# Kernel optimization log

Hardware: AMD Instinct MI355X
Metric: run time of the kernel (lower is better)

## Reference

```python
"""Hybrid autoregressive decoder trunk (DEPTH layers).

Each layer (pre-RMSNorm before every sub-layer, plain residual adds):
  1. h += 1/2 * SwiGLU_1(norm(h))                        (macaron first half-step)
  2. h += W_out [ S5-SSM group | Diff-attention group ]   (parallel head groups reading one
     normalised input through ONE combined input projection; outputs concatenated)
  3. h += CrossAttn(norm(h), norm(mem))                   (4 heads into 256 memory tokens)
  4. h += 1/2 * SwiGLU_2(norm(h))                        (macaron second half-step)
final RMSNorm.

Inputs: x (BATCH, SEQ, D_MODEL), mem (BATCH, MEM_LEN, D_MODEL), per-layer parameters stacked
along a leading DEPTH axis, one T5 relative-bias table (NUM_BUCKETS, DIFF_HEADS) shared by all layers.
Output: (BATCH, SEQ, D_MODEL).
"""
import math
import jax, jax.numpy as jnp
from jax import lax


D_MODEL = 1024
BATCH = 4
SEQ = 8192
DEPTH = 2

MEM_LEN = 256
SSM_WIDTH = D_MODEL // 2
SSM_GROUP = 16
SSM_GROUPS = SSM_WIDTH // SSM_GROUP
SSM_STATE = 64
DIFF_WIDTH = D_MODEL - SSM_WIDTH
DIFF_HEADS = 4
DIFF_V_DIM = DIFF_WIDTH // DIFF_HEADS
DIFF_QK_DIM = DIFF_V_DIM // 2
MIX_WIDTH = SSM_WIDTH + DIFF_WIDTH
IN_PROJ_WIDTH = SSM_WIDTH + 3 * DIFF_WIDTH
XATTN_HEADS = 4
XATTN_HEAD_DIM = D_MODEL // XATTN_HEADS
D_FF = ((8 * D_MODEL // 3 + 127) // 128) * 128
NUM_BUCKETS = 32
MAX_DISTANCE = 128
Q_BLOCK = 128
EPS = 1e-6


def rms_norm(x, gain):
    x32 = x.astype(jnp.float32)
    y = x32 * lax.rsqrt(jnp.mean(x32 * x32, axis=-1, keepdims=True) + EPS)
    return (y * gain.astype(jnp.float32)).astype(x.dtype)


def swiglu(x, w_gate, w_up, w_down):
    return (jax.nn.silu(x @ w_gate) * (x @ w_up)) @ w_down


def rel_bucket(rel):
    """T5 unidirectional bucket of distance rel = q_pos - k_pos (negative -> bucket 0, masked later)."""
    n = jnp.maximum(rel, 0)
    max_exact = NUM_BUCKETS // 2
    n_f = jnp.maximum(n, 1).astype(jnp.float32)
    large = max_exact + (jnp.log(n_f / max_exact) / math.log(MAX_DISTANCE / max_exact)
                         * (NUM_BUCKETS - max_exact)).astype(jnp.int32)
    large = jnp.minimum(large, NUM_BUCKETS - 1)
    return jnp.where(n < max_exact, n, large)


def s5_scan(u, lam_re, lam_im, b_re, b_im, c_re, c_im, d, log_dt):
    """u: (B, L, G, H) real. Complex diagonal state (G, P) per group, ZOH discretisation.
    Returns Re(C state) + D * u, shape (B, L, G, H), float32."""
    f32 = jnp.float32
    u32 = u.astype(f32)
    lam = lax.complex(jnp.minimum(lam_re.astype(f32), -1e-4), lam_im.astype(f32))
    dt = jnp.exp(log_dt.astype(f32))[:, None]
    lam_bar = jnp.exp(lam * dt)
    b = lax.complex(b_re.astype(f32), b_im.astype(f32))
    b_bar = ((lam_bar - 1.0) / lam)[:, :, None] * b
    bu = jnp.einsum('gph,blgh->blgp', b_bar, u32.astype(jnp.complex64))
    a = jnp.broadcast_to(lam_bar, (1, u.shape[1]) + lam_bar.shape)

    def combine(e_i, e_j):
        a_i, b_i = e_i
        a_j, b_j = e_j
        return a_j * a_i, a_j * b_i + b_j

    _, states = lax.associative_scan(combine, (a, bu), axis=1)
    c = lax.complex(c_re.astype(f32), c_im.astype(f32))
    return jnp.real(jnp.einsum('ghp,blgp->blgh', c, states)) + d.astype(f32) * u32


def diff_attention(q, k, v, lam, rel_bias):
    """Causal differential attention swept over 128-query blocks.
    q, k: (B, L, H, 2, dqk); v: (B, L, H, dv); lam scalar; rel_bias (NUM_BUCKETS, H)."""
    f32 = jnp.float32
    B, L = q.shape[0], q.shape[1]
    nb = L // Q_BLOCK
    scale = DIFF_QK_DIM ** -0.5
    k32 = k.astype(f32)
    v32 = v.astype(f32)
    q_blocks = q.astype(f32).reshape(B, nb, Q_BLOCK, DIFF_HEADS, 2, DIFF_QK_DIM).transpose(1, 0, 2, 3, 4, 5)
    starts = jnp.arange(nb, dtype=jnp.int32) * Q_BLOCK
    k_pos = jnp.arange(L, dtype=jnp.int32)
    table = rel_bias.astype(f32)

    def block(args):
        qb, start = args
        rel = (start + jnp.arange(Q_BLOCK, dtype=jnp.int32))[:, None] - k_pos[None, :]
        bias = table[rel_bucket(rel)].transpose(2, 0, 1)
        s = jnp.einsum('bqhmd,bkhmd->bhmqk', qb, k32) * scale + bias[None, :, None]
        s = jnp.where(rel >= 0, s, -jnp.inf)
        p = jax.nn.softmax(s, axis=-1)
        a = p[:, :, 0] - lam * p[:, :, 1]
        return jnp.einsum('bhqk,bkhe->bqhe', a, v32)

    out = lax.map(block, (q_blocks, starts))
    return out.transpose(1, 0, 2, 3, 4).reshape(B, L, DIFF_HEADS, DIFF_V_DIM)


def hybrid_mixer(u, w_in, lam_re, lam_im, b_re, b_im, c_re, c_im, d, log_dt, w_glu, b_glu,
                 ssm_out_norm, lq1, lk1, lq2, lk2, subln, w_out, rel_bias, lam_init):
    f32 = jnp.float32
    B, L, _ = u.shape
    z = u @ w_in
    o0 = SSM_WIDTH
    ssm_in = z[..., :o0].reshape(B, L, SSM_GROUPS, SSM_GROUP)
    q = z[..., o0:o0 + DIFF_WIDTH].reshape(B, L, DIFF_HEADS, 2, DIFF_QK_DIM)
    k = z[..., o0 + DIFF_WIDTH:o0 + 2 * DIFF_WIDTH].reshape(B, L, DIFF_HEADS, 2, DIFF_QK_DIM)
    v = z[..., o0 + 2 * DIFF_WIDTH:].reshape(B, L, DIFF_HEADS, DIFF_V_DIM)

    y = s5_scan(ssm_in, lam_re, lam_im, b_re, b_im, c_re, c_im, d, log_dt).reshape(B, L, SSM_WIDTH)
    y = jax.nn.gelu(y).astype(u.dtype) @ w_glu + b_glu
    y_val, y_gate = jnp.split(y, 2, axis=-1)
    y_ssm = rms_norm(y_val * jax.nn.sigmoid(y_gate), ssm_out_norm)

    lam = (jnp.exp(jnp.sum(lq1.astype(f32) * lk1.astype(f32)))
           - jnp.exp(jnp.sum(lq2.astype(f32) * lk2.astype(f32))) + lam_init)
    o = diff_attention(q, k, v, lam, rel_bias)
    o = rms_norm(o, subln) * (1.0 - lam_init)
    y_attn = o.reshape(B, L, DIFF_WIDTH).astype(u.dtype)

    return jnp.concatenate([y_ssm.astype(u.dtype), y_attn], axis=-1) @ w_out


def memory_cross_attention(hq, m, wq, wkv, wo):
    f32 = jnp.float32
    B, L, _ = hq.shape
    q = (hq @ wq).reshape(B, L, XATTN_HEADS, XATTN_HEAD_DIM)
    kv = (m @ wkv).reshape(B, m.shape[1], 2, XATTN_HEADS, XATTN_HEAD_DIM)
    s = jnp.einsum('bqhd,bkhd->bhqk', q.astype(f32), kv[:, :, 0].astype(f32)) * XATTN_HEAD_DIM ** -0.5
    p = jax.nn.softmax(s, axis=-1)
    o = jnp.einsum('bhqk,bkhd->bqhd', p, kv[:, :, 1].astype(f32)).astype(hq.dtype)
    return o.reshape(B, L, D_MODEL) @ wo


def setup_inputs(seed: int = 0) -> dict:
    key = jax.random.key(seed)
    ks = jax.random.split(key, 40)
    f32 = jnp.float32

    def nrm(k, shape, scale):
        return jax.random.normal(k, shape, f32) * scale

    def gain(k, shape):
        return 1.0 + 0.01 * jax.random.normal(k, shape, f32)

    Lr, D, F, G, P, H = DEPTH, D_MODEL, D_FF, SSM_GROUPS, SSM_STATE, SSM_GROUP
    lam_im0 = jnp.broadcast_to(math.pi * jnp.arange(P, dtype=f32), (Lr, G, P))
    return {
        "x": nrm(ks[0], (BATCH, SEQ, D), 1.0),
        "mem": nrm(ks[1], (BATCH, MEM_LEN, D), 1.0),
        "rel_bias": nrm(ks[2], (NUM_BUCKETS, DIFF_HEADS), 0.5),
        "ffn1_norm": gain(ks[3], (Lr, D)),
        "ffn1_w_gate": nrm(ks[4], (Lr, D, F), D ** -0.5),
        "ffn1_w_up": nrm(ks[5], (Lr, D, F), D ** -0.5),
        "ffn1_w_down": nrm(ks[6], (Lr, F, D), F ** -0.5),
        "mix_norm": gain(ks[7], (Lr, D)),
        "w_in": nrm(ks[8], (Lr, D, IN_PROJ_WIDTH), D ** -0.5),
        "ssm_lambda_re": -0.5 + 0.01 * jax.random.normal(ks[9], (Lr, G, P), f32),
        "ssm_lambda_im": lam_im0 + 0.01 * jax.random.normal(ks[10], (Lr, G, P), f32),
        "ssm_b_re": nrm(ks[11], (Lr, G, P, H), (2.0 * H) ** -0.5),
        "ssm_b_im": nrm(ks[12], (Lr, G, P, H), (2.0 * H) ** -0.5),
        "ssm_c_re": nrm(ks[13], (Lr, G, H, P), (2.0 * P) ** -0.5),
        "ssm_c_im": nrm(ks[14], (Lr, G, H, P), (2.0 * P) ** -0.5),
        "ssm_d": nrm(ks[15], (Lr, G, H), 1.0),
        "ssm_log_dt": jax.random.uniform(ks[16], (Lr, G), f32, math.log(1e-3), math.log(1e-1)),
        "ssm_w_glu": nrm(ks[17], (Lr, SSM_WIDTH, 2 * SSM_WIDTH), SSM_WIDTH ** -0.5),
        "ssm_b_glu": nrm(ks[18], (Lr, 2 * SSM_WIDTH), 0.01),
        "ssm_out_norm": gain(ks[19], (Lr, SSM_WIDTH)),
        "diff_lambda_q1": nrm(ks[20], (Lr, DIFF_QK_DIM), 0.1),
        "diff_lambda_k1": nrm(ks[21], (Lr, DIFF_QK_DIM), 0.1),
        "diff_lambda_q2": nrm(ks[22], (Lr, DIFF_QK_DIM), 0.1),
        "diff_lambda_k2": nrm(ks[23], (Lr, DIFF_QK_DIM), 0.1),
        "diff_subln": gain(ks[24], (Lr, DIFF_V_DIM)),
        "w_out": nrm(ks[25], (Lr, MIX_WIDTH, D), MIX_WIDTH ** -0.5),
        "xattn_norm": gain(ks[26], (Lr, D)),
        "mem_norm": gain(ks[27], (Lr, D)),
        "xattn_wq": nrm(ks[28], (Lr, D, D), D ** -0.5),
        "xattn_wkv": nrm(ks[29], (Lr, D, 2 * D), D ** -0.5),
        "xattn_wo": nrm(ks[30], (Lr, D, D), D ** -0.5),
        "ffn2_norm": gain(ks[31], (Lr, D)),
        "ffn2_w_gate": nrm(ks[32], (Lr, D, F), D ** -0.5),
        "ffn2_w_up": nrm(ks[33], (Lr, D, F), D ** -0.5),
        "ffn2_w_down": nrm(ks[34], (Lr, F, D), F ** -0.5),
        "final_norm": gain(ks[35], (D,)),
    }


def reference(x, mem, rel_bias, ffn1_norm, ffn1_w_gate, ffn1_w_up, ffn1_w_down, mix_norm, w_in,
              ssm_lambda_re, ssm_lambda_im, ssm_b_re, ssm_b_im, ssm_c_re, ssm_c_im, ssm_d,
              ssm_log_dt, ssm_w_glu, ssm_b_glu, ssm_out_norm, diff_lambda_q1, diff_lambda_k1,
              diff_lambda_q2, diff_lambda_k2, diff_subln, w_out, xattn_norm, mem_norm, xattn_wq,
              xattn_wkv, xattn_wo, ffn2_norm, ffn2_w_gate, ffn2_w_up, ffn2_w_down, final_norm):
    h = x
    for l in range(DEPTH):
        lam_init = 0.8 - 0.6 * math.exp(-0.3 * l)
        h = h + 0.5 * swiglu(rms_norm(h, ffn1_norm[l]), ffn1_w_gate[l], ffn1_w_up[l], ffn1_w_down[l])
        h = h + hybrid_mixer(rms_norm(h, mix_norm[l]), w_in[l], ssm_lambda_re[l], ssm_lambda_im[l],
                             ssm_b_re[l], ssm_b_im[l], ssm_c_re[l], ssm_c_im[l], ssm_d[l],
                             ssm_log_dt[l], ssm_w_glu[l], ssm_b_glu[l], ssm_out_norm[l],
                             diff_lambda_q1[l], diff_lambda_k1[l], diff_lambda_q2[l],
                             diff_lambda_k2[l], diff_subln[l], w_out[l], rel_bias, lam_init)
        h = h + memory_cross_attention(rms_norm(h, xattn_norm[l]), rms_norm(mem, mem_norm[l]),
                                       xattn_wq[l], xattn_wkv[l], xattn_wo[l])
        h = h + 0.5 * swiglu(rms_norm(h, ffn2_norm[l]), ffn2_w_gate[l], ffn2_w_up[l], ffn2_w_down[l])
    return rms_norm(h, final_norm)
```

## Files before the change

kernel.hip:

```cpp
#include <hip/hip_runtime.h>
#include <hip/hip_cooperative_groups.h>
#include <cstdio>
#include <cstdint>
namespace cg = cooperative_groups;

#define LAS __attribute__((address_space(3)))
typedef unsigned short bf16_t;
typedef short bf16x8 __attribute__((ext_vector_type(8)));
typedef float f32x4 __attribute__((ext_vector_type(4)));
typedef float f32x2 __attribute__((ext_vector_type(2)));
typedef unsigned u32x4 __attribute__((ext_vector_type(4)));
typedef unsigned u32x2 __attribute__((ext_vector_type(2)));
typedef __bf16 bf16x2_t __attribute__((ext_vector_type(2)));

#ifndef PROBE
#define PROBE 0
#endif
#ifndef DEBUG_CHECK
#define DEBUG_CHECK 0
#endif

constexpr int D = 1024, BATCH = 4, SEQ = 8192, T = BATCH * SEQ, DEPTH = 2, MEM = 256, FF = 2816;
constexpr int SSMW = 512, NG = 32, NP = 64, CH = 32  , NCH = SEQ / CH  , UPW = 640  ;
constexpr float EPS = 1e-6f, LOG2E = 1.4426950408889634f;

constexpr size_t MiB = 1u << 20;
constexpr size_t WS_CTL = 0;
constexpr size_t WS_SS = 466 * MiB;
constexpr size_t WS_SSM_SS = WS_SS + 9 * (size_t)T * 64;
constexpr size_t WS_SMALL = 3 * MiB;
constexpr size_t WS_MEMN = 4 * MiB;
constexpr size_t WS_KX = 8 * MiB;
constexpr size_t WS_VXT = 12 * MiB;
constexpr size_t WS_W = 16 * MiB, W_LAYER = 76 * MiB;
constexpr size_t W_GU1 = 0, W_D1 = 11 * MiB, W_GU2 = 16 * MiB + MiB / 2, W_D2 = 27 * MiB + MiB / 2, W_IN = 33 * MiB, W_GLU = 37 * MiB, W_OUT = 38 * MiB,
                 W_Q = 40 * MiB, W_KV = 42 * MiB, W_O = 46 * MiB, W_BM = 48 * MiB, W_MT = 56 * MiB;
constexpr size_t WS_HB = WS_W + 2 * W_LAYER;
constexpr size_t WS_AR = WS_HB + 64 * MiB;
constexpr size_t AR_UP = 0, AR_Q = 40 * MiB, AR_K = 72 * MiB, AR_VT = 104 * MiB, AR_Y = 136 * MiB, AR_MIX = 168 * MiB;
constexpr size_t AR_QX = 0, AR_P = 64 * MiB, AR_OX = 128 * MiB, AR_HID = 0;
constexpr size_t WS_END = WS_SSM_SS + 2 * (size_t)T * 64;

constexpr int LDS_BYTES = 147456;
constexpr int LDS_RED = 131072; constexpr int LDS_XB = 131072 + 8192;

struct Args { const float* in[36]; float* out; unsigned char* ws; };
typedef const __attribute__((address_space(4))) Args* KArgsP;
#define KARGS() ({ KArgsP _p = (KArgsP)__builtin_amdgcn_kernarg_segment_ptr(); asm volatile("" : "+s"(_p)); _p; })

__device__ __forceinline__ unsigned cvtpk(float lo, float hi) { f32x2 v = {lo, hi}; bf16x2_t b = __builtin_convertvector(v, bf16x2_t); return __builtin_bit_cast(unsigned, b); }
__device__ __forceinline__ float bf2f(bf16_t x) { return __uint_as_float((unsigned)x << 16); }
__device__ __forceinline__ float wave_sum(float v) {
#pragma unroll
    for (int o = 1; o < 64; o <<= 1) v += __shfl_xor(v, o);
    return v;
}
__device__ __forceinline__ float fq_sum(float v) { v += __shfl_xor(v, 16); v += __shfl_xor(v, 32); return v; }
__device__ __forceinline__ float max3f(float a, float b, float c) { float r; asm("v_max3_f32 %0, %1, %2, %3" : "=v"(r) : "v"(a), "v"(b), "v"(c)); return r; }
__device__ __forceinline__ float max2f(float a, float b) { float r; asm("v_max_f32_e32 %0, %1, %2" : "=v"(r) : "v"(a), "v"(b)); return r; }
__device__ __forceinline__ float xl_max(float v) {
    u32x2 r = __builtin_amdgcn_permlane32_swap(__float_as_uint(v), __float_as_uint(v), false, false); v = max2f(__uint_as_float(r[0]), __uint_as_float(r[1]));
    r = __builtin_amdgcn_permlane16_swap(__float_as_uint(v), __float_as_uint(v), false, false); return max2f(__uint_as_float(r[0]), __uint_as_float(r[1]));
}
__device__ __forceinline__ float fq_max(float v) { v = fmaxf(v, __shfl_xor(v, 16)); v = fmaxf(v, __shfl_xor(v, 32)); return v; }
__device__ __forceinline__ u32x4 pack8(f32x4 a, f32x4 b) { u32x4 w; w.x = cvtpk(a[0], a[1]); w.y = cvtpk(a[2], a[3]); w.z = cvtpk(b[0], b[1]); w.w = cvtpk(b[2], b[3]); return w; }
__device__ __forceinline__ float fast_exp2(float x) { return __builtin_amdgcn_exp2f(x); }
__device__ __forceinline__ float fast_rcp(float x) { return __builtin_amdgcn_rcpf(x); }
__device__ __forceinline__ float sigmoidf_(float x) { return fast_rcp(1.f + fast_exp2(-x * LOG2E)); }


__device__ __forceinline__ float ss_sum16(const float* ss16, int row) {
    const f32x4* p = (const f32x4*)(ss16 + (size_t)row * 16); const f32x4 a = p[0], b = p[1], c = p[2], d = p[3];
    return (((a[0] + a[1]) + (a[2] + a[3])) + ((b[0] + b[1]) + (b[2] + b[3]))) + (((c[0] + c[1]) + (c[2] + c[3])) + ((d[0] + d[1]) + (d[2] + d[3])));
}
#define XB_TMO      128
#define XB_XCNT(j)  (256  + 64 * (j))
#define XB_XSUB(j)  (1280 + 64 * (j))
#define XB_XGEN(j)  (2304 + 64 * (j))
#define XB_TOP      3328
#define XB_TOPGEN   3392
#define XCD_BAR_WORDS 3456
#define XB_SPIN_CAP (1u << 22)
__device__ __forceinline__ unsigned xb_ld(unsigned* p)              { return __hip_atomic_load(p, __ATOMIC_RELAXED, __HIP_MEMORY_SCOPE_AGENT); }
__device__ __forceinline__ unsigned xb_add(unsigned* p, unsigned v) { return __hip_atomic_fetch_add(p, v, __ATOMIC_RELAXED, __HIP_MEMORY_SCOPE_AGENT); }
__device__ __forceinline__ unsigned xb_xcc_id() { return (unsigned)__builtin_amdgcn_s_getreg((3 << 11) | 20) & 0xFu; }
#define XB_SPIN(cond, bar) do { unsigned _sp = 0; while (cond) { __builtin_amdgcn_s_sleep(1); \
    if ((++_sp & 255u) == 0u) { if (xb_ld(&(bar)[XB_TMO])) break; if (_sp > XB_SPIN_CAP) { atomicAdd(&(bar)[XB_TMO], 1u); break; } } } } while (0)
struct XcdBarrier { unsigned* bar; unsigned x; volatile LAS unsigned* st; };
__device__ __forceinline__ XcdBarrier xcd_barrier_post(unsigned* bar, volatile LAS unsigned* st) {
    XcdBarrier b; b.bar = bar; b.x = xb_xcc_id(); b.st = st;
    if (threadIdx.x == 0) (void)xb_add(&bar[XB_XCNT(b.x)], 1u);
    return b;
}
__device__ __forceinline__ void xcd_barrier_complete(unsigned* bar, unsigned x, unsigned& nloc, unsigned& nx) {
    const unsigned G = gridDim.x * gridDim.y * gridDim.z;
    unsigned sum, cnt, mine, sp = 0u;
    for (;;) {
        sum = 0u; cnt = 0u; mine = 0u;
#pragma unroll
        for (unsigned j = 0; j < 16; ++j) { const unsigned c = xb_ld(&bar[XB_XCNT(j)]); sum += c; cnt += (c > 0u) ? 1u : 0u; mine = (j == x) ? c : mine; }
        if (sum == G) break;
        __builtin_amdgcn_s_sleep(1);
        if ((++sp & 255u) == 0u) { if (xb_ld(&bar[XB_TMO])) break; if (sp > XB_SPIN_CAP) { atomicAdd(&bar[XB_TMO], 1u); break; } }
    }
    nloc = mine > 0u ? mine : 1u; nx = cnt > 0u ? cnt : 1u;
}
__device__ __forceinline__ void xcd_barrier(const XcdBarrier& b) {
    asm volatile("s_waitcnt vmcnt(0)" ::: "memory");
    __syncthreads();
    if (threadIdx.x == 0) {
        unsigned* bar = b.bar;
        __builtin_amdgcn_s_waitcnt(0);
        unsigned nloc = b.st[0], nx = b.st[1];
        if (nloc == 0u) { xcd_barrier_complete(bar, b.x, nloc, nx); b.st[0] = nloc; b.st[1] = nx; }
        const unsigned old = xb_add(&bar[XB_XSUB(b.x)], 1u);
        const unsigned gen = old / nloc;
        if (old + 1u == (gen + 1u) * nloc) {
            __builtin_amdgcn_fence(__ATOMIC_RELEASE, "agent");
            asm volatile("s_waitcnt vmcnt(0)" ::: "memory");
            const unsigned og = xb_add(&bar[XB_TOP], 1u);
            const unsigned tg = og / nx;
            if (og + 1u == (tg + 1u) * nx) xb_add(&bar[XB_TOPGEN], 1u);
            else XB_SPIN(xb_ld(&bar[XB_TOPGEN]) == tg, bar);
            __builtin_amdgcn_fence(__ATOMIC_ACQUIRE, "agent");
            xb_add(&bar[XB_XGEN(b.x)], 1u);
            asm volatile("s_waitcnt vmcnt(0)" ::: "memory");
        } else {
            XB_SPIN(xb_ld(&bar[XB_XGEN(b.x)]) == gen, bar);
            __builtin_amdgcn_fence(__ATOMIC_ACQUIRE, "agent");
            asm volatile("s_waitcnt vmcnt(0)" ::: "memory");
        }
    }
    __syncthreads();
}

constexpr int BM = 256, BK = 64, HALF = 128, HTB = HALF * BK * 2, NXCD = 8, WGM = 8;
__host__ __device__ __forceinline__ int lds_byte(int r, int c) { const int st = (r >> 4) * 2 + (c >> 5), rr = r & 15, cc = c & 31, ob = rr * 64 + cc * 2; return st * 1024 + (ob ^ (((ob >> 9) & 1) << 5)); }
__host__ __device__ __forceinline__ void stage_rc(int b, int& R, int& C) { const int st = b / 1024, sb = b % 1024, swz = sb ^ (((sb >> 9) & 1) << 5); R = (st >> 1) * 16 + swz / 64; C = (st & 1) * 32 + (swz % 64) / 2; }
__host__ __device__ __forceinline__ int perm32(int rho) { const int n = rho >> 4, i = rho & 15; return 8 * (i >> 2) + 4 * n + (i & 3); }

struct Unit { int pm, pn, bz; unsigned a_off, b_off; };

struct StdSched {
    int nM, nN, nwg, G, c, lda, ldb;
    __device__ void init(int M, int N, int G_, int c_, int lda_, int ldb_) { nM = M / BM; nN = N / BM; nwg = nM * nN; G = G_; c = c_; lda = lda_; ldb = ldb_; }
    __device__ bool next(int i, Unit& u) const {
        const long L = (long)i * G + c; if (L >= nwg) return false;
        int wgid = (int)L; { const int q = nwg / NXCD, r = nwg % NXCD, xcd = wgid % NXCD, off = wgid / NXCD; wgid = (xcd < r ? xcd * (q + 1) : r * (q + 1) + (xcd - r) * q) + off; }
        const int nig = WGM * nN, gid = wgid / nig, fm = gid * WGM, gsz = (nM - fm) < WGM ? (nM - fm) : WGM;
        u.pm = fm + ((wgid % nig) % gsz); u.pn = (wgid % nig) / gsz; u.bz = 0;
        u.a_off = (unsigned)(u.pm * BM) * (unsigned)lda; u.b_off = (unsigned)(u.pn * BM) * (unsigned)ldb; return true;
    }
};
struct Ssm1Sched {
    int c;
    __device__ bool next(int i, Unit& u) const {
        if (i > 0 || c >= BATCH * NG) return false;
        u.pm = 0; u.pn = 0; u.bz = c; u.a_off = (unsigned)c * NCH * UPW; u.b_off = (unsigned)(c & 31) * 256 * 512; return true;
    }
};
struct WkvSched {
    int G, c;
    __device__ bool next(int i, Unit& u) const {
        if (c < 128) return false;
        const int L = (c - 128) + i * (G - 128); if (L >= 64) return false;
        const int layer = L >> 5, rem = L & 31; u.pm = rem >> 3; u.pn = rem & 7; u.bz = layer;
        u.a_off = (unsigned)layer * 1024 * 1024 + (unsigned)u.pm * 256 * 1024; u.b_off = (unsigned)layer * (unsigned)(W_LAYER / 2) + (unsigned)u.pn * 256 * 1024; return true;
    }
};
struct Ssm2Sched {
    int G, c;
    __device__ bool next(int i, Unit& u) const {
        const int L = c + i * G; if (L >= 2 * BATCH * NG) return false;
        u.bz = L >> 1; u.pn = L & 1; u.pm = 0; u.a_off = (unsigned)u.bz * NCH * UPW; u.b_off = ((unsigned)(u.bz & 31) * 512 + (unsigned)u.pn * 256) * UPW; return true;
    }
};
struct XaSched {
    int G, c; unsigned bs_b, bs_h;
    __device__ bool next(int i, Unit& u) const {
        const int L = c + i * G; if (L >= 512) return false;
        const int bh = L >> 5; u.pm = L & 31; u.pn = 0; u.bz = bh; const int b = bh >> 2, h = bh & 3;
        u.a_off = ((unsigned)(b * SEQ + u.pm * 256)) * 1024 + h * 256; u.b_off = (unsigned)b * bs_b + (unsigned)h * bs_h; return true;
    }
};

template <class Epi, class Sched, bool ALIGN_EPI>
__device__ __forceinline__ void gemm_phase(LAS unsigned char* lds, const bf16_t* Ab, const bf16_t* Bb, int lda, int ldb, int K, const Sched& S, Epi& E) {
    int tid = threadIdx.x; asm volatile("" : "+v"(tid));
    const int wid = __builtin_amdgcn_readfirstlane(tid >> 6), lane = tid & 63, wr = wid >> 2, wc = wid & 3, fr = lane & 15, fq = lane >> 4;
    const int nt = K / BK;
    unsigned voffA[2], voffB[2]; int aoff, boff;
#define PG8_LANEOFFS(tt) do { _Pragma("unroll") for (int i = 0; i < 2; ++i) { int R, C; stage_rc((tt) * 16 + i * 8192, R, C); const int Rb = (R & ~31) + perm32(R & 31); \
        voffA[i] = (unsigned)(R * lda + C) * 2u; voffB[i] = (unsigned)(Rb * ldb + C) * 2u; } \
        aoff = lds_byte(wr * 64 + ((tt) & 15), (((tt) >> 4) & 3) * 8); boff = lds_byte(wc * 32 + ((tt) & 15), (((tt) >> 4) & 3) * 8); } while (0)
    PG8_LANEOFFS(tid);
    const unsigned kstep = (unsigned)(BK * 2);
    const unsigned hstepA = (unsigned)HALF * lda * 2, hstepB = (unsigned)HALF * ldb * 2;
    const unsigned ldsw = (unsigned)wid * 1024u;
#define PG8_SA(b, h) (((b) * 2 + (h)) * HTB)
#define PG8_SB(b, h) ((4 + (b) * 2 + (h)) * HTB)
#define PG8_STAGE(bufoff, gbase, voff) do { _Pragma("unroll") for (int _i = 0; _i < 2; ++_i) \
        __builtin_amdgcn_global_load_lds((const unsigned*)((const char*)(gbase) + (voff)[_i]), (LAS unsigned*)(lds + (bufoff) + ldsw + _i * 8192), 16, 0, 0); } while (0)
#define PG8_LDA(dst, b, h) do { _Pragma("unroll") for (int m = 0; m < 4; ++m) _Pragma("unroll") for (int k = 0; k < 2; ++k) dst[m][k] = *(const LAS bf16x8*)(lds + PG8_SA(b, h) + aoff + m * 2048 + k * 1024); } while (0)
#define PG8_LDB(dst, b, h) do { _Pragma("unroll") for (int n = 0; n < 2; ++n) _Pragma("unroll") for (int k = 0; k < 2; ++k) dst[n][k] = *(const LAS bf16x8*)(lds + PG8_SB(b, h) + boff + n * 2048 + k * 1024); } while (0)
#define PG8_MMA(ai, bj, At, Bt) do { __builtin_amdgcn_s_setprio(1); _Pragma("unroll") for (int m = 0; m < 4; ++m) _Pragma("unroll") for (int n = 0; n < 2; ++n) _Pragma("unroll") for (int k = 0; k < 2; ++k) \
        acc[ai][bj][m][n] = __builtin_amdgcn_mfma_f32_16x16x32_bf16(Bt[n][k], At[m][k], acc[ai][bj][m][n], 0, 0, 0); __builtin_amdgcn_s_setprio(0); } while (0)
#define PG8_WAIT_V(n) asm volatile("s_waitcnt vmcnt(" #n ")" ::: "memory")
#define PG8_WAIT_L(n) asm volatile("s_waitcnt lgkmcnt(" #n ")" ::: "memory")
#define PG8_BAR __builtin_amdgcn_s_barrier()
#define PG8_SCHED __builtin_amdgcn_sched_barrier(0)
    Unit cur, nxt; int ui = 0;
    if (!S.next(0, cur)) return;
    f32x4 acc[2][2][4][2];
#pragma unroll
    for (int a = 0; a < 2; ++a)
#pragma unroll
        for (int b = 0; b < 2; ++b)
#pragma unroll
            for (int m = 0; m < 4; ++m)
#pragma unroll
                for (int n = 0; n < 2; ++n) acc[a][b][m][n] = (f32x4){0.f, 0.f, 0.f, 0.f};
    bf16x8 At[4][2], B0[2][2], B1[2][2];
    const char* cA = (const char*)(Ab + cur.a_off); const char* cB = (const char*)(Bb + cur.b_off);
    PG8_STAGE(PG8_SB(0, 0), cB, voffB); PG8_STAGE(PG8_SB(0, 1), cB + hstepB, voffB); PG8_STAGE(PG8_SA(0, 0), cA, voffA); PG8_STAGE(PG8_SA(0, 1), cA + hstepA, voffA);
    if (wr == 1) PG8_BAR;
    PG8_WAIT_V(2); PG8_BAR;
    PG8_STAGE(PG8_SB(1, 0), cB + kstep, voffB); PG8_STAGE(PG8_SA(1, 0), cA + kstep, voffA); PG8_STAGE(PG8_SB(1, 1), cB + hstepB + kstep, voffB);
    PG8_WAIT_V(6); PG8_BAR;
    for (;;) {
        const bool has_next = S.next(ui + 1, nxt);
        const char* nA = has_next ? (const char*)(Ab + nxt.a_off) : cA; const char* nB = has_next ? (const char*)(Bb + nxt.b_off) : cB;
        for (int t = 0; t < nt; t += 2) {
            const bool last = (t == nt - 2);
            const char* a1 = cA + (unsigned)(t + 1) * kstep;
            const char* a2 = last ? nA : cA + (unsigned)(t + 2) * kstep; const char* b2 = last ? nB : cB + (unsigned)(t + 2) * kstep;
            const char* a3 = a2 + kstep; const char* b3 = b2 + kstep;
            PG8_LDB(B0, 0, 0); PG8_LDB(B1, 0, 1); PG8_SCHED; PG8_LDA(At, 0, 0); PG8_STAGE(PG8_SA(1, 1), a1 + hstepA, voffA);
            PG8_WAIT_V(8); PG8_WAIT_L(0); PG8_BAR; PG8_MMA(0, 0, At, B0); PG8_MMA(0, 1, At, B1); PG8_BAR; PG8_SCHED;
            PG8_LDA(At, 0, 1); PG8_STAGE(PG8_SB(0, 0), b2, voffB); PG8_STAGE(PG8_SB(0, 1), b2 + hstepB, voffB); PG8_STAGE(PG8_SA(0, 0), a2, voffA);
            PG8_WAIT_V(8); PG8_WAIT_L(0); PG8_BAR; PG8_MMA(1, 0, At, B0); PG8_MMA(1, 1, At, B1); PG8_BAR; PG8_SCHED;
            PG8_LDB(B0, 1, 0); PG8_LDB(B1, 1, 1); PG8_SCHED; PG8_LDA(At, 1, 0); PG8_STAGE(PG8_SA(0, 1), a2 + hstepA, voffA);
            PG8_WAIT_V(8); PG8_WAIT_L(0); PG8_BAR; PG8_MMA(0, 0, At, B0); PG8_MMA(0, 1, At, B1); PG8_BAR; PG8_SCHED;
            PG8_LDA(At, 1, 1); PG8_STAGE(PG8_SB(1, 0), b3, voffB); PG8_STAGE(PG8_SB(1, 1), b3 + hstepB, voffB); PG8_STAGE(PG8_SA(1, 0), a3, voffA);
            PG8_WAIT_V(8); PG8_WAIT_L(0); PG8_BAR; PG8_MMA(1, 0, At, B0); PG8_MMA(1, 1, At, B1); PG8_BAR; PG8_SCHED;
        }
        if constexpr (ALIGN_EPI) { if (wr == 0) PG8_BAR; }
        if constexpr (!Epi::AFTER_DRAIN) { int t2 = threadIdx.x; asm volatile("" : "+v"(t2)); E(acc, cur, wr, wc, t2 & 15, (t2 >> 4) & 3); }
        if (!has_next) break;
#pragma unroll
        for (int a = 0; a < 2; ++a)
#pragma unroll
            for (int b = 0; b < 2; ++b)
#pragma unroll
                for (int m = 0; m < 4; ++m)
#pragma unroll
                    for (int n = 0; n < 2; ++n) acc[a][b][m][n] = (f32x4){0.f, 0.f, 0.f, 0.f};
        cur = nxt; cA = nA; cB = nB; ++ui;
        { int t3 = threadIdx.x; asm volatile("" : "+v"(t3)); PG8_LANEOFFS(t3); }
        if constexpr (ALIGN_EPI) { if (wr == 1) PG8_BAR; }
    }
    PG8_WAIT_V(0);
    if constexpr (!ALIGN_EPI) { if (wr == 0) PG8_BAR; }
    PG8_BAR;
    if constexpr (Epi::AFTER_DRAIN) { E.fused(acc, cur, wr, wc, fr, fq, lds, wid, lane); }
#undef PG8_LANEOFFS
#undef PG8_SA
#undef PG8_SB
#undef PG8_STAGE
#undef PG8_LDA
#undef PG8_LDB
#undef PG8_MMA
#undef PG8_WAIT_V
#undef PG8_WAIT_L
#undef PG8_BAR
#undef PG8_SCHED
}

typedef f32x4 (&AccRef)[2][2][4][2];

struct EpiFfnUp {
    static constexpr bool AFTER_DRAIN = false;
    bf16_t* H; const float* ss;
    __device__ __forceinline__ void operator()(AccRef acc, const Unit& u, int wr, int wc, int fr, int fq) const {
#pragma unroll
        for (int ai = 0; ai < 2; ++ai)
#pragma unroll
            for (int m = 0; m < 4; ++m) {
                const int row = u.pm * 256 + ai * 128 + wr * 64 + m * 16 + fr;
                const float rs = rsqrtf(ss_sum16(ss, row) * (1.f / D) + EPS);
                f32x4 o[2];
#pragma unroll
                for (int n = 0; n < 2; ++n)
#pragma unroll
                    for (int j = 0; j < 4; ++j) { const float g = acc[ai][0][m][n][j] * rs, up = acc[ai][1][m][n][j] * rs; o[n][j] = g * sigmoidf_(g) * up; }
                *(u32x4*)(H + (size_t)row * FF + u.pn * 128 + wc * 32 + 8 * fq) = pack8(o[0], o[1]);
            }
    }
};
struct EpiResid {
    static constexpr bool AFTER_DRAIN = false;
    bf16_t* hb; float* ssn; float scale;
    __device__ __forceinline__ void operator()(AccRef acc, const Unit& u, int wr, int wc, int fr, int fq) const {
#pragma unroll
        for (int ai = 0; ai < 2; ++ai)
#pragma unroll
            for (int m = 0; m < 4; ++m) {
                const int row = u.pm * 256 + ai * 128 + wr * 64 + m * 16 + fr; float part = 0.f;
#pragma unroll
                for (int bj = 0; bj < 2; ++bj) {
                    const size_t idx = (size_t)row * D + u.pn * 256 + bj * 128 + wc * 32 + 8 * fq;
                    const u32x4 ow = *(const u32x4*)(hb + idx);
                    f32x4 v0, v1;
                    v0[0] = __uint_as_float(ow.x << 16); v0[1] = __uint_as_float(ow.x & 0xffff0000u); v0[2] = __uint_as_float(ow.y << 16); v0[3] = __uint_as_float(ow.y & 0xffff0000u);
                    v1[0] = __uint_as_float(ow.z << 16); v1[1] = __uint_as_float(ow.z & 0xffff0000u); v1[2] = __uint_as_float(ow.w << 16); v1[3] = __uint_as_float(ow.w & 0xffff0000u);
                    v0 = v0 + acc[ai][bj][m][0] * scale; v1 = v1 + acc[ai][bj][m][1] * scale;
                    *(u32x4*)(hb + idx) = pack8(v0, v1);
                    part += (v0[0] * v0[0] + v0[1] * v0[1]) + (v0[2] * v0[2] + v0[3] * v0[3]) + (v1[0] * v1[0] + v1[1] * v1[1]) + (v1[2] * v1[2] + v1[3] * v1[3]);
                }
                part = fq_sum(part);
                if (fq == 0) ssn[(size_t)row * 16 + u.pn * 4 + wc] = part;
            }
    }
};
struct EpiWin {
    static constexpr bool AFTER_DRAIN = false;
    unsigned char* arp; const float* ss;
    __device__ __forceinline__ void operator()(AccRef acc, const Unit& u, int wr, int wc, int fr, int fq) const {
        bf16_t* up = (bf16_t*)(arp + AR_UP); bf16_t* qb = (bf16_t*)(arp + AR_Q); bf16_t* kb = (bf16_t*)(arp + AR_K); bf16_t* vt = (bf16_t*)(arp + AR_VT);
        const int sel = u.pn >> 1;
#pragma unroll
        for (int ai = 0; ai < 2; ++ai)
#pragma unroll
            for (int m = 0; m < 4; ++m) {
                const int row = u.pm * 256 + ai * 128 + wr * 64 + m * 16 + fr;
                float rs = rsqrtf(ss_sum16(ss, row) * (1.f / D) + EPS);
                if (sel == 1) rs *= 0.125f * LOG2E;
                const int b = row >> 13, t = row & (SEQ - 1);
#pragma unroll
                for (int bj = 0; bj < 2; ++bj) {
                    const int c = (u.pn & 1) * 256 + bj * 128 + wc * 32 + 8 * fq;
                    const f32x4 v0 = acc[ai][bj][m][0] * rs, v1 = acc[ai][bj][m][1] * rs;
                    if (sel == 0) { const int g = c >> 4, hi0 = c & 15;
                        *(u32x4*)(up + ((size_t)((b * NG + g) * NCH + (t >> 5))) * UPW + (t & 31) * 16 + hi0) = pack8(v0, v1);
                    } else if (sel == 1) { *(u32x4*)(qb + (size_t)row * 512 + c) = pack8(v0, v1);
                    } else if (sel == 2) { *(u32x4*)(kb + (size_t)row * 512 + c) = pack8(v0, v1);
                    } else { const int h = c >> 7, dv = c & 127; bf16_t* p = vt + ((size_t)((b * 4 + h) * 128 + dv)) * SEQ + t;
                        const u32x4 w = pack8(v0, v1);
                        p[0] = (bf16_t)(w.x & 0xffff); p[SEQ] = (bf16_t)(w.x >> 16); p[2 * SEQ] = (bf16_t)(w.y & 0xffff); p[3 * SEQ] = (bf16_t)(w.y >> 16);
                        p[4 * SEQ] = (bf16_t)(w.z & 0xffff); p[5 * SEQ] = (bf16_t)(w.z >> 16); p[6 * SEQ] = (bf16_t)(w.w & 0xffff); p[7 * SEQ] = (bf16_t)(w.w >> 16);
                    }
                }
            }
    }
};
__device__ __forceinline__ float gelu_tanh(float x) { const float z = 0.7978845608028654f * (x + 0.044715f * x * x * x); return x * fast_rcp(1.f + fast_exp2(-2.f * LOG2E * z)); }
struct EpiSsm2 {
    static constexpr bool AFTER_DRAIN = false;
    bf16_t* yb;
    __device__ __forceinline__ void operator()(AccRef acc, const Unit& u, int wr, int wc, int fr, int fq) const {
        const int b = u.bz >> 5, g = u.bz & 31;
#pragma unroll
        for (int ai = 0; ai < 2; ++ai)
#pragma unroll
            for (int m = 0; m < 4; ++m) {
                const int ch = ai * 128 + wr * 64 + m * 16 + fr;
#pragma unroll
                for (int bj = 0; bj < 2; ++bj) {
                    const int cc = u.pn * 256 + bj * 128 + wc * 32 + 8 * fq, t = cc >> 4, ho0 = cc & 15;
                    f32x4 v0, v1;
#pragma unroll
                    for (int j = 0; j < 4; ++j) { v0[j] = gelu_tanh(acc[ai][bj][m][0][j]); v1[j] = gelu_tanh(acc[ai][bj][m][1][j]); }
                    *(u32x4*)(yb + ((size_t)(b * SEQ + ch * CH + t)) * 512 + g * 16 + ho0) = pack8(v0, v1);
                }
            }
    }
};
struct EpiGlu {
    static constexpr bool AFTER_DRAIN = false;
    bf16_t* mix; const float* bglu; float* ssq;
    __device__ __forceinline__ void operator()(AccRef acc, const Unit& u, int wr, int wc, int fr, int fq) const {
        const int c0 = u.pn * 128 + wc * 32 + 8 * fq;
        const f32x4 bv0 = *(const f32x4*)(bglu + c0), bv1 = *(const f32x4*)(bglu + c0 + 4), bg0 = *(const f32x4*)(bglu + 512 + c0), bg1 = *(const f32x4*)(bglu + 512 + c0 + 4);
#pragma unroll
        for (int ai = 0; ai < 2; ++ai)
#pragma unroll
            for (int m = 0; m < 4; ++m) {
                const int row = u.pm * 256 + ai * 128 + wr * 64 + m * 16 + fr;
                f32x4 o0, o1; float part = 0.f;
#pragma unroll
                for (int j = 0; j < 4; ++j) {
                    o0[j] = (acc[ai][0][m][0][j] + bv0[j]) * sigmoidf_(acc[ai][1][m][0][j] + bg0[j]);
                    o1[j] = (acc[ai][0][m][1][j] + bv1[j]) * sigmoidf_(acc[ai][1][m][1][j] + bg1[j]);
                    part += o0[j] * o0[j] + o1[j] * o1[j];
                }
                *(u32x4*)(mix + (size_t)row * D + c0) = pack8(o0, o1);
                part = fq_sum(part);
                if (fq == 0) ssq[(size_t)row * 16 + u.pn * 4 + wc] = part;
            }
    }
};
struct EpiWq {
    static constexpr bool AFTER_DRAIN = false;
    bf16_t* O; const float* ss; float mul;
    __device__ __forceinline__ void operator()(AccRef acc, const Unit& u, int wr, int wc, int fr, int fq) const {
#pragma unroll
        for (int ai = 0; ai < 2; ++ai)
#pragma unroll
            for (int m = 0; m < 4; ++m) {
                const int row = u.pm * 256 + ai * 128 + wr * 64 + m * 16 + fr;
                const float rs = rsqrtf(ss_sum16(ss, row) * (1.f / D) + EPS) * mul;
#pragma unroll
                for (int bj = 0; bj < 2; ++bj)
                    *(u32x4*)(O + (size_t)row * D + u.pn * 256 + bj * 128 + wc * 32 + 8 * fq) = pack8(acc[ai][bj][m][0] * rs, acc[ai][bj][m][1] * rs);
            }
    }
};
struct EpiWkv {
    static constexpr bool AFTER_DRAIN = false;
    bf16_t *kx, *vxt;
    __device__ __forceinline__ void operator()(AccRef acc, const Unit& u, int wr, int wc, int fr, int fq) const {
        const size_t lo = (size_t)u.bz * 1024 * 1024;
#pragma unroll
        for (int ai = 0; ai < 2; ++ai)
#pragma unroll
            for (int m = 0; m < 4; ++m) {
                const int row = u.pm * 256 + ai * 128 + wr * 64 + m * 16 + fr;
#pragma unroll
                for (int bj = 0; bj < 2; ++bj) {
                    const int col = u.pn * 256 + bj * 128 + wc * 32 + 8 * fq;
                    const u32x4 w = pack8(acc[ai][bj][m][0], acc[ai][bj][m][1]);
                    if (u.pn < 4) *(u32x4*)(kx + lo + (size_t)row * 1024 + col) = w;
                    else { const int c2 = col - 1024, h = c2 >> 8, d = c2 & 255, b = row >> 8, mm = row & 255;
                        bf16_t* p = vxt + lo + ((size_t)((b * 4 + h) * 256 + d)) * 256 + mm;
                        p[0] = (bf16_t)(w.x & 0xffff); p[256] = (bf16_t)(w.x >> 16); p[512] = (bf16_t)(w.y & 0xffff); p[768] = (bf16_t)(w.y >> 16);
                        p[1024] = (bf16_t)(w.z & 0xffff); p[1280] = (bf16_t)(w.z >> 16); p[1536] = (bf16_t)(w.w & 0xffff); p[1792] = (bf16_t)(w.w >> 16); }
                }
            }
    }
};
struct EpiSoftmax {
    static constexpr bool AFTER_DRAIN = false;
    bf16_t* P; LAS float* red;
    __device__ __forceinline__ void operator()(AccRef acc, const Unit& u, int wr, int wc, int fr, int fq) const {
        const int b = u.bz >> 2, h = u.bz & 3;
        float mx[2][4];
#pragma unroll
        for (int ai = 0; ai < 2; ++ai)
#pragma unroll
            for (int m = 0; m < 4; ++m) {
                float v = -INFINITY;
#pragma unroll
                for (int bj = 0; bj < 2; ++bj)
#pragma unroll
                    for (int n = 0; n < 2; ++n)
#pragma unroll
                        for (int j = 0; j < 4; ++j) v = fmaxf(v, acc[ai][bj][m][n][j]);
                v = fq_max(v);
                const int rl = ai * 128 + wr * 64 + m * 16 + fr;
                if (fq == 0) red[rl * 4 + wc] = v;
            }
        asm volatile("s_waitcnt lgkmcnt(0)" ::: "memory"); __builtin_amdgcn_s_barrier(); asm volatile("" ::: "memory");
#pragma unroll
        for (int ai = 0; ai < 2; ++ai)
#pragma unroll
            for (int m = 0; m < 4; ++m) {
                const int rl = ai * 128 + wr * 64 + m * 16 + fr;
                const f32x4 r4 = *(const LAS f32x4*)(red + rl * 4);
                const float M = fmaxf(fmaxf(r4[0], r4[1]), fmaxf(r4[2], r4[3]));
                float s = 0.f;
#pragma unroll
                for (int bj = 0; bj < 2; ++bj)
#pragma unroll
                    for (int n = 0; n < 2; ++n)
#pragma unroll
                        for (int j = 0; j < 4; ++j) { const float p = fast_exp2(acc[ai][bj][m][n][j] - M); acc[ai][bj][m][n][j] = p; s += p; }
                s = fq_sum(s);
                if (fq == 0) red[1024 + rl * 4 + wc] = s;
            }
        asm volatile("s_waitcnt lgkmcnt(0)" ::: "memory"); __builtin_amdgcn_s_barrier(); asm volatile("" ::: "memory");
#pragma unroll
        for (int ai = 0; ai < 2; ++ai)
#pragma unroll
            for (int m = 0; m < 4; ++m) {
                const int rl = ai * 128 + wr * 64 + m * 16 + fr;
                const f32x4 r4 = *(const LAS f32x4*)(red + 1024 + rl * 4);
                const float inv = 1.f / ((r4[0] + r4[1]) + (r4[2] + r4[3]));
                const size_t row = (size_t)b * SEQ + u.pm * 256 + rl;
#pragma unroll
                for (int bj = 0; bj < 2; ++bj)
                    *(u32x4*)(P + row * D + h * 256 + bj * 128 + wc * 32 + 8 * fq) = pack8(acc[ai][bj][m][0] * inv, acc[ai][bj][m][1] * inv);
            }
    }
};
struct EpiNull {
    static constexpr bool AFTER_DRAIN = false;
    float* sink;
    __device__ __forceinline__ void operator()(AccRef acc, const Unit& u, int wr, int wc, int fr, int fq) const {
        float t = 0.f;
#pragma unroll
        for (int ai = 0; ai < 2; ++ai)
#pragma unroll
            for (int bj = 0; bj < 2; ++bj)
#pragma unroll
                for (int m = 0; m < 4; ++m)
#pragma unroll
                    for (int n = 0; n < 2; ++n) t += acc[ai][bj][m][n][0] + acc[ai][bj][m][n][1] + acc[ai][bj][m][n][2] + acc[ai][bj][m][n][3];
        if (t == 12345.678f) sink[u.pm] = t;
    }
};
struct EpiPV {
    static constexpr bool AFTER_DRAIN = false;
    bf16_t* O;
    __device__ __forceinline__ void operator()(AccRef acc, const Unit& u, int wr, int wc, int fr, int fq) const {
        const int b = u.bz >> 2, h = u.bz & 3;
#pragma unroll
        for (int ai = 0; ai < 2; ++ai)
#pragma unroll
            for (int m = 0; m < 4; ++m) {
                const size_t row = (size_t)b * SEQ + u.pm * 256 + ai * 128 + wr * 64 + m * 16 + fr;
#pragma unroll
                for (int bj = 0; bj < 2; ++bj)
                    *(u32x4*)(O + row * D + h * 256 + bj * 128 + wc * 32 + 8 * fq) = pack8(acc[ai][bj][m][0], acc[ai][bj][m][1]);
            }
    }
};
struct EpiSsm1 {
    static constexpr bool AFTER_DRAIN = true;
    bf16_t* up; const float *lam_re, *lam_im, *log_dt;
    __device__ __forceinline__ void operator()(AccRef, const Unit&, int, int, int, int) const {}
    __device__ __forceinline__ void fused(AccRef acc, const Unit& u, int wr, int wc, int fr, int fq, LAS unsigned char* lds, int wid, int lane) const {
        LAS float* L = (LAS float*)lds;
#pragma unroll
        for (int ai = 0; ai < 2; ++ai)
#pragma unroll
            for (int m = 0; m < 4; ++m) {
                const int rl = ai * 128 + wr * 64 + m * 16 + fr;
#pragma unroll
                for (int n = 0; n < 2; ++n) { const int col = wc * 32 + 8 * fq + 4 * n; *(LAS f32x4*)(L + rl * 128 + (col ^ ((rl & 15) << 3))) = acc[ai][0][m][n]; }
            }
        __syncthreads();
        if (wid == 0) {
            const int g = u.bz & 31, p = lane;
            const float dt = expf(log_dt[g]) * (float)CH;
            const float lr = fminf(lam_re[g * NP + p], -1e-4f), li = lam_im[g * NP + p];
            const float mag = expf(lr * dt); float sn, cs; sincosf(li * dt, &sn, &cs);
            const float ar = mag * cs, aim = mag * sn;
            float xr = 0.f, xi = 0.f;
            unsigned* dst = (unsigned*)(up + (size_t)u.bz * NCH * UPW + 512) + p;
            for (int c = 0; c < NCH; ++c) {
                dst[(size_t)c * (UPW / 2)] = cvtpk(xr, xi);
                const f32x2 l2 = *(const LAS f32x2*)(L + c * 128 + ((2 * p) ^ ((c & 15) << 3)));
                const float nr = ar * xr - aim * xi + l2[0], ni = ar * xi + aim * xr + l2[1];
                xr = nr; xi = ni;
            }
        }
        __syncthreads();
    }
};

struct GainSpec { const float* g1; const float* g2; float g2s; };
__device__ __forceinline__ float gain_of(const GainSpec& gs, int k) {
    if (!gs.g1) return 1.f;
    if (gs.g2 && k >= 512) return gs.g2[(k - 512) & 127] * gs.g2s;
    return gs.g1[k];
}
__device__ __forceinline__ void transpose_item(const float* W, int K, int N, bf16_t* WT, bool il, int nh, int hb, const GainSpec gs, LAS float* scr, int item, int lane) {
    const int nblk = N / 32, kb = item / nblk, nb = item % nblk, k0 = 64 * kb, n0 = 32 * nb;
    float tv[32];
#pragma unroll
    for (int i = 0; i < 32; ++i) { const int kk = 2 * i + (lane >> 5); tv[i] = W[(size_t)(k0 + kk) * N + n0 + (lane & 31)]; }
#pragma unroll
    for (int i = 0; i < 32; ++i) { const int kk = 2 * i + (lane >> 5); scr[kk * 33 + (lane & 31)] = tv[i] * gain_of(gs, k0 + kk); }
    asm volatile("s_waitcnt lgkmcnt(0)" ::: "memory");
    const int c = lane & 7;
#pragma unroll
    for (int j = 0; j < 4; ++j) { const int n = (lane >> 3) + 8 * j; const LAS float* s = scr + (8 * c) * 33 + n;
        u32x4 o; o.x = cvtpk(s[0 * 33], s[1 * 33]); o.y = cvtpk(s[2 * 33], s[3 * 33]); o.z = cvtpk(s[4 * 33], s[5 * 33]); o.w = cvtpk(s[6 * 33], s[7 * 33]);
        int row = n0 + n; if (il) { const int jj = row % nh, half = hb + row / nh; row = (jj >> 7) * 256 + half * 128 + (jj & 127); }
        *(u32x4*)(WT + (size_t)row * K + k0 + 8 * c) = o; }
    asm volatile("s_waitcnt lgkmcnt(0)" ::: "memory");
}

__device__ __forceinline__ void ssm_matrices(KArgsP a, int l, int g, LAS unsigned char* lds, bf16_t* Bm, bf16_t* Mt) {
    int tid = threadIdx.x; asm volatile("" : "+v"(tid));
    LAS f32x2* lamtab = (LAS f32x2*)lds;
    LAS f32x2* cc = (LAS f32x2*)(lds + 16896);
    LAS f32x2* bb = (LAS f32x2*)(lds + 16896 + 8192);
    LAS float* Kt = (LAS float*)(lds + 16896 + 16384);
    const float* lam_re = a->in[9] + (size_t)(l * NG + g) * NP; const float* lam_im = a->in[10] + (size_t)(l * NG + g) * NP;
    const float* b_re = a->in[11] + (size_t)(l * NG + g) * NP * 16; const float* b_im = a->in[12] + (size_t)(l * NG + g) * NP * 16;
    const float* c_re = a->in[13] + (size_t)(l * NG + g) * 16 * NP; const float* c_im = a->in[14] + (size_t)(l * NG + g) * 16 * NP;
    const float* dd = a->in[15] + (size_t)(l * NG + g) * 16;
    const float dt = expf(a->in[16][l * NG + g]);
    for (int idx = tid; idx < 33 * 64; idx += 512) { const int tau = idx >> 6, p = idx & 63;
        const float lr = fminf(lam_re[p], -1e-4f), li = lam_im[p]; const float zr = lr * dt * (float)tau, zi = li * dt * (float)tau;
        const float mag = expf(zr); float sn, cs; sincosf(zi, &sn, &cs); lamtab[idx] = (f32x2){mag * cs, mag * sn}; }
    for (int idx = tid; idx < 1024; idx += 512) {
        cc[idx] = (f32x2){c_re[idx], c_im[idx]};
        const int p = idx >> 4;
        const float lr = fminf(lam_re[p], -1e-4f), li = lam_im[p]; const float mag = expf(lr * dt); float sn, cs; sincosf(li * dt, &sn, &cs);
        const float ar = mag * cs - 1.f, ai = mag * sn, den = 1.f / (lr * lr + li * li);
        const float qr = (ar * lr + ai * li) * den, qi = (ai * lr - ar * li) * den;
        const float br = b_re[idx], bi = b_im[idx];
        bb[idx] = (f32x2){qr * br - qi * bi, qr * bi + qi * br};
    }
    __syncthreads();
    for (int idx = tid; idx < 32 * 256; idx += 512) { const int tau = idx >> 8, ho = (idx >> 4) & 15, hi = idx & 15; float s = 0.f;
        for (int p = 0; p < NP; ++p) { const f32x2 c = cc[ho * 64 + p], lm = lamtab[tau * 64 + p], b = bb[p * 16 + hi];
            const float wr_ = c[0] * lm[0] - c[1] * lm[1], wi_ = c[0] * lm[1] + c[1] * lm[0]; s += wr_ * b[0] - wi_ * b[1]; }
        if (tau == 0 && ho == hi) s += dd[ho];
        Kt[idx] = s; }
    __syncthreads();
    for (int ch = tid; ch < 512 * 80; ch += 512) { const int n = ch / 80, kc = ch % 80, t = n >> 4, ho = n & 15, k0 = kc * 8; float v[8];
        if (k0 < 512) { const int s = k0 >> 4, hi0 = k0 & 15;
#pragma unroll
            for (int j = 0; j < 8; ++j) v[j] = (s <= t) ? Kt[(t - s) * 256 + ho * 16 + hi0 + j] : 0.f;
        } else { const int p0 = (k0 - 512) >> 1;
#pragma unroll
            for (int j = 0; j < 4; ++j) { const f32x2 c = cc[ho * 64 + p0 + j], lm = lamtab[(t + 1) * 64 + p0 + j];
                v[2 * j] = c[0] * lm[0] - c[1] * lm[1]; v[2 * j + 1] = -(c[0] * lm[1] + c[1] * lm[0]); } }
        u32x4 o; o.x = cvtpk(v[0], v[1]); o.y = cvtpk(v[2], v[3]); o.z = cvtpk(v[4], v[5]); o.w = cvtpk(v[6], v[7]);
        *(u32x4*)(Mt + (size_t)n * UPW + k0) = o; }
    for (int ch = tid; ch < 256 * 64; ch += 512) { const int n = ch >> 6, k0 = (ch & 63) * 8; float v[8];
        if (n < 128) { const int p = n >> 1, ri = n & 1, s = k0 >> 4, hi0 = k0 & 15; const f32x2 lm = lamtab[(CH - 1 - s) * 64 + p];
#pragma unroll
            for (int j = 0; j < 8; ++j) { const f32x2 b = bb[p * 16 + hi0 + j]; v[j] = ri ? (lm[0] * b[1] + lm[1] * b[0]) : (lm[0] * b[0] - lm[1] * b[1]); }
        } else {
#pragma unroll
            for (int j = 0; j < 8; ++j) v[j] = 0.f; }
        u32x4 o; o.x = cvtpk(v[0], v[1]); o.y = cvtpk(v[2], v[3]); o.z = cvtpk(v[4], v[5]); o.w = cvtpk(v[6], v[7]);
        *(u32x4*)(Bm + (size_t)n * 512 + k0) = o; }
    __syncthreads();
}

__device__ __forceinline__ void prologue(KArgsP a, LAS unsigned char* lds, int G) {
    unsigned char* ws = a->ws;
    int tid = threadIdx.x; asm volatile("" : "+v"(tid));
    const int lane = tid & 63, wave = tid >> 6, bid = blockIdx.x;
    for (int it = bid; it < DEPTH * NG; it += G) { const int l = it >> 5, g = it & 31;
        ssm_matrices(a, l, g, lds, (bf16_t*)(ws + WS_W + l * W_LAYER + W_BM) + (size_t)g * 256 * 512, (bf16_t*)(ws + WS_W + l * W_LAYER + W_MT) + (size_t)g * 512 * UPW); }
    if (bid == 0) {
        float* sm = (float*)(ws + WS_SMALL);
        if (tid < 128) { const int l = tid >> 6, i = tid & 63;
            const float d1 = wave_sum(a->in[20][l * 64 + i] * a->in[21][l * 64 + i]), d2 = wave_sum(a->in[22][l * 64 + i] * a->in[23][l * 64 + i]);
            if (i == 0) sm[l] = expf(d1) - expf(d2) + (0.8f - 0.6f * expf(-0.3f * (float)l)); }
        for (int idx = tid; idx < 4 * 132; idx += 512) { const int h = idx / 132, n = idx % 132; int bk;
            if (n < 16) bk = n; else { const float nf = (float)n; int lg = 16 + (int)(logf(nf / 16.f) / 2.0794415416798357f * 16.f); bk = lg < 31 ? lg : 31; }
            sm[16 + idx] = a->in[2][bk * 4 + h] * LOG2E; }
    }
    { LAS float* scr = (LAS float*)(lds + wave * 16384);
      const int gw = bid * 8 + wave, NGW = G * 8;
      const int nssm = (G > DEPTH * NG) ? DEPTH * NG : 0;
      for (int it = (bid - nssm) * 8 + wave; bid >= nssm && it < DEPTH * 12288; it += (G - nssm) * 8) {
          const int l = it / 12288; int r = it % 12288; unsigned char* wl = ws + WS_W + l * W_LAYER;
          const GainSpec none{nullptr, nullptr, 0.f};
          if (r < 1408) { transpose_item(a->in[4] + (size_t)l * D * FF, D, FF, (bf16_t*)(wl + W_GU1), true, FF, 0, GainSpec{a->in[3] + l * D, nullptr, 0.f}, scr, r, lane); continue; } r -= 1408;
          if (r < 1408) { transpose_item(a->in[5] + (size_t)l * D * FF, D, FF, (bf16_t*)(wl + W_GU1), true, FF, 1, GainSpec{a->in[3] + l * D, nullptr, 0.f}, scr, r, lane); continue; } r -= 1408;
          if (r < 1408) { transpose_item(a->in[6] + (size_t)l * FF * D, FF, D, (bf16_t*)(wl + W_D1), false, 1, 0, none, scr, r, lane); continue; } r -= 1408;
          if (r < 1408) { transpose_item(a->in[32] + (size_t)l * D * FF, D, FF, (bf16_t*)(wl + W_GU2), true, FF, 0, GainSpec{a->in[31] + l * D, nullptr, 0.f}, scr, r, lane); continue; } r -= 1408;
          if (r < 1408) { transpose_item(a->in[33] + (size_t)l * D * FF, D, FF, (bf16_t*)(wl + W_GU2), true, FF, 1, GainSpec{a->in[31] + l * D, nullptr, 0.f}, scr, r, lane); continue; } r -= 1408;
          if (r < 1408) { transpose_item(a->in[34] + (size_t)l * FF * D, FF, D, (bf16_t*)(wl + W_D2), false, 1, 0, none, scr, r, lane); continue; } r -= 1408;
          if (r < 1024) { transpose_item(a->in[8] + (size_t)l * D * 2048, D, 2048, (bf16_t*)(wl + W_IN), false, 1, 0, GainSpec{a->in[7] + l * D, nullptr, 0.f}, scr, r, lane); continue; } r -= 1024;
          if (r < 256) { transpose_item(a->in[17] + (size_t)l * 512 * 1024, 512, 1024, (bf16_t*)(wl + W_GLU), true, 512, 0, none, scr, r, lane); continue; } r -= 256;
          if (r < 512) { transpose_item(a->in[25] + (size_t)l * D * D, D, D, (bf16_t*)(wl + W_OUT), false, 1, 0, GainSpec{a->in[19] + l * 512, a->in[24] + l * 128, 1.f - (0.8f - 0.6f * expf(-0.3f * (float)l))}, scr, r, lane); continue; } r -= 512;
          if (r < 512) { transpose_item(a->in[28] + (size_t)l * D * D, D, D, (bf16_t*)(wl + W_Q), false, 1, 0, GainSpec{a->in[26] + l * D, nullptr, 0.f}, scr, r, lane); continue; } r -= 512;
          if (r < 1024) { transpose_item(a->in[29] + (size_t)l * D * 2048, D, 2048, (bf16_t*)(wl + W_KV), false, 1, 0, none, scr, r, lane); continue; } r -= 1024;
          transpose_item(a->in[30] + (size_t)l * D * D, D, D, (bf16_t*)(wl + W_O), false, 1, 0, none, scr, r, lane);
      }
      for (int row = gw; row < T + DEPTH * BATCH * MEM; row += NGW) {
          const bool ismem = row >= T; const int mr = row - T, l = mr >> 10, mrow = mr & 1023;
          const float* src = ismem ? a->in[1] + (size_t)mrow * D : a->in[0] + (size_t)row * D;
          f32x4 v[4]; float s = 0.f;
#pragma unroll
          for (int j = 0; j < 4; ++j) { v[j] = *((const f32x4*)src + lane + 64 * j); s += (v[j][0] * v[j][0] + v[j][1] * v[j][1]) + (v[j][2] * v[j][2] + v[j][3] * v[j][3]); }
          s = wave_sum(s);
          if (!ismem) { if (lane < 16) ((float*)(ws + WS_SS))[(size_t)row * 16 + lane] = lane == 0 ? s : 0.f;
#pragma unroll
              for (int j = 0; j < 4; ++j) *((u32x2*)(ws + WS_HB + (size_t)row * D * 2) + lane + 64 * j) = (u32x2){cvtpk(v[j][0], v[j][1]), cvtpk(v[j][2], v[j][3])};
          } else { const float rs = rsqrtf(s * (1.f / D) + EPS); const float* gn = a->in[27] + l * D;
#pragma unroll
              for (int j = 0; j < 4; ++j) { const f32x4 gg = *((const f32x4*)gn + lane + 64 * j);
                  *((u32x2*)(ws + WS_MEMN + ((size_t)l * 1024 + mrow) * D * 2) + lane + 64 * j) = (u32x2){cvtpk(v[j][0] * rs * gg[0], v[j][1] * rs * gg[1]), cvtpk(v[j][2] * rs * gg[2], v[j][3] * rs * gg[3])}; }
          }
      }
    }
}

constexpr int AT_KROW = 256, AT_VROW = 128, AT_KBUF = 64 * AT_KROW, AT_VBUF = 128 * AT_VROW;
constexpr int AT_NBUF = 3, AT_K0 = 0, AT_V0 = AT_NBUF * AT_KBUF, AT_BIAS = AT_V0 + AT_NBUF * AT_VBUF;

__device__ __forceinline__ void at_pv(LAS unsigned char* Vb, int r, int g, const bf16x8 (&pfr)[2][2], f32x4 (&o)[2][8], f32x4 (&ol)[2]) {
    bf16x8 vfa[8], vfb[8];
#pragma unroll
    for (int db = 0; db < 4; ++db)
#pragma unroll
        for (int kk = 0; kk < 2; ++kk) vfa[db * 2 + kk] = *(const LAS bf16x8*)(Vb + (db * 16 + r) * AT_VROW + (((kk * 4 + g) ^ (r >> 1)) * 16));
    __builtin_amdgcn_sched_barrier(0);
#pragma unroll
    for (int db = 0; db < 4; ++db)
#pragma unroll
        for (int kk = 0; kk < 2; ++kk) vfb[db * 2 + kk] = *(const LAS bf16x8*)(Vb + ((db + 4) * 16 + r) * AT_VROW + (((kk * 4 + g) ^ (r >> 1)) * 16));
    __builtin_amdgcn_sched_barrier(0);
    __builtin_amdgcn_s_setprio(1);
#pragma unroll
    for (int kk = 0; kk < 2; ++kk) {
#pragma unroll
        for (int db = 0; db < 4; ++db) {
            o[0][db] = __builtin_amdgcn_mfma_f32_16x16x32_bf16(vfa[db * 2 + kk], pfr[0][kk], o[0][db], 0, 0, 0);
            o[1][db] = __builtin_amdgcn_mfma_f32_16x16x32_bf16(vfa[db * 2 + kk], pfr[1][kk], o[1][db], 0, 0, 0); }
        __builtin_amdgcn_sched_barrier(0); }
#pragma unroll
    for (int kk = 0; kk < 2; ++kk) {
#pragma unroll
        for (int db = 0; db < 4; ++db) {
            o[0][db + 4] = __builtin_amdgcn_mfma_f32_16x16x32_bf16(vfb[db * 2 + kk], pfr[0][kk], o[0][db + 4], 0, 0, 0);
            o[1][db + 4] = __builtin_amdgcn_mfma_f32_16x16x32_bf16(vfb[db * 2 + kk], pfr[1][kk], o[1][db + 4], 0, 0, 0); }
        __builtin_amdgcn_sched_barrier(0); }
    { const short one = (short)0x3F80; const bf16x8 ones = {one, one, one, one, one, one, one, one};
#pragma unroll
      for (int kk = 0; kk < 2; ++kk) { ol[0] = __builtin_amdgcn_mfma_f32_16x16x32_bf16(ones, pfr[0][kk], ol[0], 0, 0, 0); ol[1] = __builtin_amdgcn_mfma_f32_16x16x32_bf16(ones, pfr[1][kk], ol[1], 0, 0, 0); } }
    __builtin_amdgcn_s_setprio(0);
    __builtin_amdgcn_sched_barrier(0);
}

__device__ __forceinline__ void at_qk_sm(LAS unsigned char* Kb, const LAS float* biasl, int r, int g, int k0, int qw0, int qrow, float cfar,
                                         const bf16x8 (&qf)[2][2], float (&mrow)[2], f32x4 (&ol)[2], f32x4 (&o)[2][8], bf16x8 (&pfr)[2][2], bool first) {
    f32x4 s[2][4];
    const bool far = (qw0 - (k0 + 63)) >= 128;
    const float cf = far ? cfar : 0.f;
    const float ci0 = first ? cf : cf - mrow[0], ci1 = first ? cf : cf - mrow[1];
    bf16x8 kfa[8], kfb[8];
#pragma unroll
    for (int kb = 0; kb < 4; ++kb)
#pragma unroll
        for (int ks = 0; ks < 2; ++ks) kfa[kb * 2 + ks] = *(const LAS bf16x8*)(Kb + (kb * 16 + r) * AT_KROW + (((ks * 4 + g) ^ r) * 16));
    __builtin_amdgcn_sched_barrier(0);
#pragma unroll
    for (int kb = 0; kb < 4; ++kb)
#pragma unroll
        for (int ks = 0; ks < 2; ++ks) kfb[kb * 2 + ks] = *(const LAS bf16x8*)(Kb + (kb * 16 + r) * AT_KROW + (((8 + ks * 4 + g) ^ r) * 16));
    __builtin_amdgcn_sched_barrier(0);
    __builtin_amdgcn_s_setprio(1);
#pragma unroll
    for (int kb = 0; kb < 4; ++kb) s[0][kb] = __builtin_amdgcn_mfma_f32_16x16x32_bf16(kfa[kb * 2], qf[0][0], (f32x4){ci0, ci0, ci0, ci0}, 0, 0, 0);
    __builtin_amdgcn_sched_barrier(0);
#pragma unroll
    for (int kb = 0; kb < 4; ++kb) s[0][kb] = __builtin_amdgcn_mfma_f32_16x16x32_bf16(kfa[kb * 2 + 1], qf[0][1], s[0][kb], 0, 0, 0);
    __builtin_amdgcn_sched_barrier(0);
#pragma unroll
    for (int kb = 0; kb < 4; ++kb) s[1][kb] = __builtin_amdgcn_mfma_f32_16x16x32_bf16(kfb[kb * 2], qf[1][0], (f32x4){ci1, ci1, ci1, ci1}, 0, 0, 0);
    __builtin_amdgcn_sched_barrier(0);
#pragma unroll
    for (int kb = 0; kb < 4; ++kb) s[1][kb] = __builtin_amdgcn_mfma_f32_16x16x32_bf16(kfb[kb * 2 + 1], qf[1][1], s[1][kb], 0, 0, 0);
    __builtin_amdgcn_s_setprio(0);
    __builtin_amdgcn_sched_barrier(0);
    if (!far) {
        float badd[4][4];
#pragma unroll
        for (int kb = 0; kb < 4; ++kb)
#pragma unroll
            for (int j = 0; j < 4; ++j) { const int key = k0 + (kb >> 1) * 32 + g * 8 + (kb & 1) * 4 + j, dist = qrow - key;
                const int idx = dist < 0 ? 0 : (dist > 128 ? 128 : dist);
                badd[kb][j] = biasl[idx]; }
#pragma unroll
        for (int kb = 0; kb < 4; ++kb)
#pragma unroll
            for (int j = 0; j < 4; ++j) { const int key = k0 + (kb >> 1) * 32 + g * 8 + (kb & 1) * 4 + j;
                const float ad = (qrow >= key) ? badd[kb][j] : -INFINITY;
                s[0][kb][j] += ad; s[1][kb][j] += ad; }
    }
#pragma unroll
    for (int m = 0; m < 2; ++m) {
        float mx = max3f(s[m][0][0], s[m][0][1], s[m][0][2]);
        mx = max3f(mx, s[m][0][3], s[m][1][0]); mx = max3f(mx, s[m][1][1], s[m][1][2]); mx = max3f(mx, s[m][1][3], s[m][2][0]);
        mx = max3f(mx, s[m][2][1], s[m][2][2]); mx = max3f(mx, s[m][2][3], s[m][3][0]); mx = max3f(mx, s[m][3][1], s[m][3][2]); mx = max2f(mx, s[m][3][3]);
        mx = xl_max(mx);
        if (first || __any(mx > 6.0f)) {
            const float delta = first ? mx : fmaxf(mx, 0.f), alpha = first ? 0.f : fast_exp2(-delta);
            mrow[m] = first ? delta : mrow[m] + delta;
            ol[m] = ol[m] * alpha;
#pragma unroll
            for (int db = 0; db < 8; ++db) o[m][db] = o[m][db] * alpha;
#pragma unroll
            for (int kb = 0; kb < 4; ++kb) s[m][kb] = s[m][kb] - delta;
        }
#pragma unroll
        for (int kb = 0; kb < 4; ++kb)
#pragma unroll
            for (int j = 0; j < 4; ++j) s[m][kb][j] = fast_exp2(s[m][kb][j]);
#pragma unroll
        for (int kk = 0; kk < 2; ++kk) { const u32x4 pw = pack8(s[m][2 * kk], s[m][2 * kk + 1]); pfr[m][kk] = __builtin_bit_cast(bf16x8, pw); }
    }
}

__device__ __forceinline__ void attn_qblock(int b, int h, int q0, float lam, LAS unsigned char* lds, const bf16_t* qbuf, const bf16_t* kbuf, const bf16_t* vT, bf16_t* mix, const float* bias_g) {
    int tid = threadIdx.x; asm volatile("" : "+v"(tid));
    const int lane = tid & 63, w = __builtin_amdgcn_readfirstlane(tid >> 6), r = lane & 15, g = lane >> 4;
    const bool grpB = w >= 4;
    const int qw0 = q0 + w * 16, qrow = qw0 + r;
    LAS float* biasl = (LAS float*)(lds + AT_BIAS);
    __syncthreads();
    if (tid < 129) biasl[tid] = bias_g[h * 132 + tid];
    bf16x8 qf[2][2];
    { const bf16_t* qp = qbuf + ((size_t)(b * SEQ + qrow)) * 512 + h * 128 + g * 8;
#pragma unroll
      for (int m = 0; m < 2; ++m)
#pragma unroll
          for (int ks = 0; ks < 2; ++ks) qf[m][ks] = *(const bf16x8*)(qp + m * 64 + ks * 32); }
    f32x4 o[2][8];
#pragma unroll
    for (int m = 0; m < 2; ++m)
#pragma unroll
        for (int db = 0; db < 8; ++db) o[m][db] = (f32x4){0.f, 0.f, 0.f, 0.f};
    float mrow[2] = {0.f, 0.f};
    f32x4 ol[2] = {(f32x4){0.f, 0.f, 0.f, 0.f}, (f32x4){0.f, 0.f, 0.f, 0.f}};
    bf16x8 pfr[2][2];
#pragma unroll
    for (int m = 0; m < 2; ++m)
#pragma unroll
        for (int kk = 0; kk < 2; ++kk) pfr[m][kk] = (bf16x8){0, 0, 0, 0, 0, 0, 0, 0};
    const int ntiles = (q0 + 128) >> 6;
    unsigned gk[2], lk[2], gv[2], lv[2];
#pragma unroll
    for (int i = 0; i < 2; ++i) { const int c = tid + i * 512;
        { const int key = c >> 4, ch = c & 15, rho = ((key >> 5) * 2 + ((key >> 2) & 1)) * 16 + ((key >> 3) & 3) * 4 + (key & 3); gk[i] = key * 512 + ch * 8; lk[i] = rho * AT_KROW + ((ch ^ (rho & 15)) * 16); }
        { const int dv = c >> 3, ch = c & 7; gv[i] = dv * SEQ + ch * 8; lv[i] = dv * AT_VROW + ((ch ^ ((dv >> 1) & 7)) * 16); } }
    const bf16_t* kbase = kbuf + ((size_t)b * SEQ) * 512 + h * 128;
    const bf16_t* vbase = vT + ((size_t)(b * 4 + h) * 128) * SEQ;
    u32x4 kreg[2], vreg[2];
#pragma unroll
    for (int i = 0; i < 2; ++i) { kreg[i] = *(const u32x4*)(kbase + gk[i]); vreg[i] = *(const u32x4*)(vbase + gv[i]); }
#pragma unroll
    for (int i = 0; i < 2; ++i) { *(LAS u32x4*)(lds + AT_K0 + lk[i]) = kreg[i]; *(LAS u32x4*)(lds + AT_V0 + lv[i]) = vreg[i]; }
    __syncthreads();
    const float cfar = biasl[128];
    int cur = 0; bool pend = false;
    for (int kt = 0; kt < ntiles; ++kt) {
        const int k0 = kt * 64, nxt = (cur == AT_NBUF - 1) ? 0 : cur + 1, prv = (cur == 0) ? AT_NBUF - 1 : cur - 1;
        const bool pf = (kt + 1 < ntiles);
        if (pf) {
#pragma unroll
            for (int i = 0; i < 2; ++i) { kreg[i] = *(const u32x4*)(kbase + (size_t)(k0 + 64) * 512 + gk[i]); vreg[i] = *(const u32x4*)(vbase + (k0 + 64) + gv[i]); } }
        const bool active = (k0 <= qw0 + 15);
        if (grpB && pend) at_pv(lds + AT_V0 + prv * AT_VBUF, r, g, pfr, o, ol);
        if (active) at_qk_sm(lds + AT_K0 + cur * AT_KBUF, biasl, r, g, k0, qw0, qrow, cfar, qf, mrow, ol, o, pfr, kt == 0);
        if (!grpB && active) at_pv(lds + AT_V0 + cur * AT_VBUF, r, g, pfr, o, ol);
        pend = active;
        if (pf) {
#pragma unroll
            for (int i = 0; i < 2; ++i) { *(LAS u32x4*)(lds + AT_K0 + nxt * AT_KBUF + lk[i]) = kreg[i]; *(LAS u32x4*)(lds + AT_V0 + nxt * AT_VBUF + lv[i]) = vreg[i]; } }
        __syncthreads();
        cur = nxt;
    }
    if (grpB && pend) { const int prv = (cur == 0) ? AT_NBUF - 1 : cur - 1; at_pv(lds + AT_V0 + prv * AT_VBUF, r, g, pfr, o, ol); }
    const float inv0 = 1.f / ol[0][0], inv1 = lam / ol[1][0];
    float ssq = 0.f;
#pragma unroll
    for (int db = 0; db < 8; ++db)
#pragma unroll
        for (int j = 0; j < 4; ++j) { const float v = o[0][db][j] * inv0 - o[1][db][j] * inv1; o[0][db][j] = v; ssq += v * v; }
    ssq = fq_sum(ssq);
    const float rn = rsqrtf(ssq * (1.f / 128.f) + EPS);
    bf16_t* op = mix + ((size_t)(b * SEQ + qrow)) * D + 512 + h * 128 + g * 4;
#pragma unroll
    for (int db = 0; db < 8; ++db) *(u32x2*)(op + db * 16) = (u32x2){cvtpk(o[0][db][0] * rn, o[0][db][1] * rn), cvtpk(o[0][db][2] * rn, o[0][db][3] * rn)};
}

#if DEBUG_CHECK
__device__ __forceinline__ unsigned hash_u(unsigned x) { x ^= x >> 16; x *= 0x7feb352dU; x ^= x >> 15; x *= 0x846ca68bU; x ^= x >> 16; return x; }
__device__ __forceinline__ void dbg_flag(unsigned* ctl, int id, float got, float ref, float rtol, float atol) {
    const float d = fabsf(got - ref);
    if (!(d <= atol + rtol * fabsf(ref))) atomicAdd(ctl + 64 + id, 1u);
}
#endif

__global__ void __launch_bounds__(512, 2) fwd_kernel(Args a) {
    extern __shared__ __attribute__((aligned(16))) unsigned char lds_raw[];
    LAS unsigned char* lds = (LAS unsigned char*)lds_raw;
    cg::grid_group grid = cg::this_grid();
    const int G = gridDim.x;
#define PH KArgsP ka = KARGS(); int bid = blockIdx.x, G = gridDim.x, tidl = threadIdx.x; asm volatile("" : "+s"(bid), "+s"(G), "+v"(tidl)); const int lane = tidl & 63, wave = tidl >> 6; (void)lane; (void)wave; unsigned char* ws = ka->ws; float* ssb = (float*)(ws + WS_SS); float* ssm_ss = (float*)(ws + WS_SSM_SS); const float* smalls = (const float*)(ws + WS_SMALL); \
    bf16_t* hb = (bf16_t*)(ws + WS_HB); unsigned char* ar = ws + WS_AR; unsigned char* wl = ws + WS_W + l * W_LAYER; float* hbuf = ka->out; \
    (void)ssb; (void)ssm_ss; (void)smalls; (void)hb; (void)ar; (void)wl; (void)hbuf;
    if (threadIdx.x < 2) ((LAS unsigned*)(lds + LDS_XB))[threadIdx.x] = 0u;
    __syncthreads();
    XcdBarrier xbar = xcd_barrier_post((unsigned*)(KARGS()->ws + WS_CTL) + 1024, (volatile LAS unsigned*)(lds + LDS_XB));
    for (int rep = 0; rep < (PROBE == 5 ? 2 : 1); ++rep) prologue(KARGS(), lds, G);
    grid.sync();
#define GSYNC() xcd_barrier(xbar)

    for (int l = 0; l < DEPTH; ++l) {
        if (PROBE == 4) { for (int rep = 0; rep < 10; ++rep) GSYNC(); }
        for (int rep = 0; rep < (PROBE == 2 ? 2 : 1); ++rep)
        { PH StdSched S; S.init(T, 2 * FF, G, bid, D, D); EpiFfnUp E{(bf16_t*)(ar + AR_HID), ssb + (size_t)(4 * l + 0) * T * 16};
          gemm_phase<EpiFfnUp, StdSched, true>(lds, hb, (const bf16_t*)(wl + W_GU1), D, D, D, S, E); }
        GSYNC();
        if (PROBE == 6) { PH StdSched S; S.init(T, D, G, bid, FF, FF); EpiNull E{(float*)(ws + WS_CTL + 20000)};
          gemm_phase<EpiNull, StdSched, false>(lds, (const bf16_t*)(ar + AR_HID), (const bf16_t*)(wl + W_D1), FF, FF, FF, S, E); }
        for (int rep = (PROBE == 7 ? 0 : 1); rep < 2; ++rep)
        { PH StdSched S; S.init(T, D, G, bid, FF, FF); EpiResid E{hb, ssb + (size_t)(4 * l + 1) * T * 16, (PROBE == 7 && rep == 0) ? 0.f : 0.5f};
          gemm_phase<EpiResid, StdSched, true>(lds, (const bf16_t*)(ar + AR_HID), (const bf16_t*)(wl + W_D1), FF, FF, FF, S, E); }
        GSYNC();
        for (int rep = 0; rep < (PROBE == 3 ? 2 : 1); ++rep)
        { PH StdSched S; S.init(T, 2048, G, bid, D, D); EpiWin E{ar, ssb + (size_t)(4 * l + 1) * T * 16};
          gemm_phase<EpiWin, StdSched, true>(lds, hb, (const bf16_t*)(wl + W_IN), D, D, D, S, E); }
        GSYNC();
        for (int rep = 0; rep < (PROBE == 3 ? 2 : 1); ++rep)
        if ((int)blockIdx.x < 128) { PH Ssm1Sched S{bid}; EpiSsm1 E{(bf16_t*)(ar + AR_UP), ka->in[9] + (size_t)l * NG * NP, ka->in[10] + (size_t)l * NG * NP, ka->in[16] + (size_t)l * NG};
          gemm_phase<EpiSsm1, Ssm1Sched, false>(lds, (const bf16_t*)(ar + AR_UP), (const bf16_t*)(wl + W_BM), UPW, 512, 512, S, E); }
        else if (l == 0) { PH WkvSched S{G, bid}; EpiWkv E{(bf16_t*)(ws + WS_KX), (bf16_t*)(ws + WS_VXT)};
          gemm_phase<EpiWkv, WkvSched, false>(lds, (const bf16_t*)(ws + WS_MEMN), (const bf16_t*)(ws + WS_W + W_KV), D, D, D, S, E); }
        GSYNC();
        for (int rep = 0; rep < (PROBE == 3 ? 2 : 1); ++rep)
        { PH Ssm2Sched S{G, bid}; EpiSsm2 E{(bf16_t*)(ar + AR_Y)};
          gemm_phase<EpiSsm2, Ssm2Sched, false>(lds, (const bf16_t*)(ar + AR_UP), (const bf16_t*)(wl + W_MT), UPW, UPW, UPW, S, E); }
        GSYNC();
        for (int rep = 0; rep < (PROBE == 8 ? 2 : 1); ++rep)
        { PH StdSched S; S.init(T, 1024, G, bid, 512, 512); EpiGlu E{(bf16_t*)(ar + AR_MIX), ka->in[18] + (size_t)l * 1024, ssm_ss + (size_t)l * T * 16};
          gemm_phase<EpiGlu, StdSched, true>(lds, (const bf16_t*)(ar + AR_Y), (const bf16_t*)(wl + W_GLU), 512, 512, 512, S, E); }
        GSYNC();
        { PH const float lam = smalls[l];
          for (int rep = 0; rep < (PROBE == 1 ? 2 : 1); ++rep)
          for (int uidx = bid; uidx < 512; uidx += G) {
              int bh = uidx >> 5, j = uidx & 31;
              if (G == 256) { bh = (bid & 7) + 8 * (uidx >> 8); j = bid >> 3; }
              const int b = bh >> 2, h = bh & 3;
              attn_qblock(b, h, j * 128, lam, lds, (const bf16_t*)(ar + AR_Q), (const bf16_t*)(ar + AR_K), (const bf16_t*)(ar + AR_VT), (bf16_t*)(ar + AR_MIX), smalls + 16);
              attn_qblock(b, h, (63 - j) * 128, lam, lds, (const bf16_t*)(ar + AR_Q), (const bf16_t*)(ar + AR_K), (const bf16_t*)(ar + AR_VT), (bf16_t*)(ar + AR_MIX), smalls + 16); }
          bf16_t* mix = (bf16_t*)(ar + AR_MIX); const float* sq = ssm_ss + (size_t)l * T * 16;
          for (int row = bid * 8 + wave; row < T; row += G * 8) { const float rs = rsqrtf(ss_sum16(sq, row) * (1.f / 512.f) + EPS);
              u32x4* p = (u32x4*)(mix + (size_t)row * D) + lane; u32x4 v = *p;
              v.x = cvtpk(__uint_as_float(v.x << 16) * rs, __uint_as_float(v.x & 0xffff0000u) * rs); v.y = cvtpk(__uint_as_float(v.y << 16) * rs, __uint_as_float(v.y & 0xffff0000u) * rs);
              v.z = cvtpk(__uint_as_float(v.z << 16) * rs, __uint_as_float(v.z & 0xffff0000u) * rs); v.w = cvtpk(__uint_as_float(v.w << 16) * rs, __uint_as_float(v.w & 0xffff0000u) * rs);
              *p = v; } }
        GSYNC();
        for (int rep = (PROBE == 7 ? 0 : 1); rep < 2; ++rep)
        { PH StdSched S; S.init(T, D, G, bid, D, D); EpiResid E{hb, ssb + (size_t)(4 * l + 2) * T * 16, (PROBE == 7 && rep == 0) ? 0.f : 1.f};
          gemm_phase<EpiResid, StdSched, true>(lds, (const bf16_t*)(ar + AR_MIX), (const bf16_t*)(wl + W_OUT), D, D, D, S, E); }
        GSYNC();
        for (int rep = 0; rep < (PROBE == 3 ? 2 : 1); ++rep)
        { PH StdSched S; S.init(T, D, G, bid, D, D); EpiWq E{(bf16_t*)(ar + AR_QX), ssb + (size_t)(4 * l + 2) * T * 16, 0.0625f * LOG2E};
          gemm_phase<EpiWq, StdSched, true>(lds, hb, (const bf16_t*)(wl + W_Q), D, D, D, S, E); }
        GSYNC();
        for (int rep = 0; rep < (PROBE == 3 ? 2 : 1); ++rep)
        { PH XaSched S{G, bid, (unsigned)MEM * 1024, 256u}; EpiSoftmax E{(bf16_t*)(ar + AR_P), (LAS float*)(lds + LDS_RED)};
          gemm_phase<EpiSoftmax, XaSched, true>(lds, (const bf16_t*)(ar + AR_QX), (const bf16_t*)(ws + WS_KX) + (size_t)l * 1024 * 1024, D, D, 256, S, E); }
        GSYNC();
        for (int rep = 0; rep < (PROBE == 3 ? 2 : 1); ++rep)
        { PH XaSched S{G, bid, 4u * 65536u, 65536u}; EpiPV E{(bf16_t*)(ar + AR_OX)};
          gemm_phase<EpiPV, XaSched, false>(lds, (const bf16_t*)(ar + AR_P), (const bf16_t*)(ws + WS_VXT) + (size_t)l * 1024 * 1024, D, 256, 256, S, E); }
        GSYNC();
        for (int rep = (PROBE == 7 ? 0 : 1); rep < 2; ++rep)
        { PH StdSched S; S.init(T, D, G, bid, D, D); EpiResid E{hb, ssb + (size_t)(4 * l + 3) * T * 16, (PROBE == 7 && rep == 0) ? 0.f : 1.f};
          gemm_phase<EpiResid, StdSched, true>(lds, (const bf16_t*)(ar + AR_OX), (const bf16_t*)(wl + W_O), D, D, D, S, E); }
        GSYNC();
        for (int rep = 0; rep < (PROBE == 2 ? 2 : 1); ++rep)
        { PH StdSched S; S.init(T, 2 * FF, G, bid, D, D); EpiFfnUp E{(bf16_t*)(ar + AR_HID), ssb + (size_t)(4 * l + 3) * T * 16};
          gemm_phase<EpiFfnUp, StdSched, true>(lds, hb, (const bf16_t*)(wl + W_GU2), D, D, D, S, E); }
        GSYNC();
        if (PROBE == 6) { PH StdSched S; S.init(T, D, G, bid, FF, FF); EpiNull E{(float*)(ws + WS_CTL + 20000)};
          gemm_phase<EpiNull, StdSched, false>(lds, (const bf16_t*)(ar + AR_HID), (const bf16_t*)(wl + W_D2), FF, FF, FF, S, E); }
        for (int rep = (PROBE == 7 ? 0 : 1); rep < 2; ++rep)
        { PH StdSched S; S.init(T, D, G, bid, FF, FF); EpiResid E{hb, ssb + (size_t)(4 * l + 4) * T * 16, (PROBE == 7 && rep == 0) ? 0.f : 0.5f};
          gemm_phase<EpiResid, StdSched, true>(lds, (const bf16_t*)(ar + AR_HID), (const bf16_t*)(wl + W_D2), FF, FF, FF, S, E); }
        GSYNC();
    }
    { const int l = 0; PH const float* sq = ssb + (size_t)8 * T * 16; const float* gn = ka->in[35];
      for (int row = bid * 8 + wave; row < T; row += G * 8) { const float rs = rsqrtf(ss_sum16(sq, row) * (1.f / D) + EPS);
#pragma unroll
          for (int j = 0; j < 2; ++j) { const u32x4 w = *((const u32x4*)(hb + (size_t)row * D) + lane + 64 * j);
              const f32x4 g0 = *((const f32x4*)gn + 2 * (lane + 64 * j)), g1 = *((const f32x4*)gn + 2 * (lane + 64 * j) + 1);
              f32x4 v0, v1;
              v0[0] = __uint_as_float(w.x << 16) * rs * g0[0]; v0[1] = __uint_as_float(w.x & 0xffff0000u) * rs * g0[1]; v0[2] = __uint_as_float(w.y << 16) * rs * g0[2]; v0[3] = __uint_as_float(w.y & 0xffff0000u) * rs * g0[3];
              v1[0] = __uint_as_float(w.z << 16) * rs * g1[0]; v1[1] = __uint_as_float(w.z & 0xffff0000u) * rs * g1[1]; v1[2] = __uint_as_float(w.w << 16) * rs * g1[2]; v1[3] = __uint_as_float(w.w & 0xffff0000u) * rs * g1[3];
              f32x4* op = (f32x4*)(hbuf + (size_t)row * D) + 2 * (lane + 64 * j); op[0] = v0; op[1] = v1; } } }
}

extern "C" void kernel_launch(void* const* d_in, const int* in_sizes, int n_in, void* d_out, int out_size, void* d_ws, size_t ws_size, hipStream_t stream) {
    static int grid = 0;
    if (grid == 0) {
        if (n_in != 36 || out_size != T * D || ws_size < WS_END) { fprintf(stderr, "kernel_launch: unexpected problem (n_in %d out %d ws %zu)\n", n_in, out_size, ws_size); grid = -1; return; }
        int dev = 0, cus = 0, per_cu = 0;
        if (hipGetDevice(&dev) != hipSuccess || hipDeviceGetAttribute(&cus, hipDeviceAttributeMultiprocessorCount, dev) != hipSuccess) { grid = -1; return; }
        if (hipFuncSetAttribute((const void*)fwd_kernel, hipFuncAttributeMaxDynamicSharedMemorySize, LDS_BYTES) != hipSuccess) { fprintf(stderr, "hipFuncSetAttribute failed\n"); grid = -1; return; }
        if (hipOccupancyMaxActiveBlocksPerMultiprocessor(&per_cu, (const void*)fwd_kernel, 512, LDS_BYTES) != hipSuccess || per_cu < 1) { fprintf(stderr, "occupancy query: %d\n", per_cu); }
        (void)hipGetLastError();
        grid = cus;
        if (grid != 256) fprintf(stderr, "kernel_launch: %d CUs (expected 256)\n", grid);
    }
    if (grid < 0) return;
    (void)hipMemsetAsync((char*)d_ws + WS_CTL, 0, 32768, stream);
    Args a{};
    for (int i = 0; i < 36; ++i) a.in[i] = (const float*)d_in[i];
    a.out = (float*)d_out; a.ws = (unsigned char*)d_ws;
    void* args[] = {&a};
    hipError_t e = hipLaunchCooperativeKernel((const void*)fwd_kernel, dim3(grid), dim3(512), args, LDS_BYTES, stream);
    if (e != hipSuccess) fprintf(stderr, "cooperative launch failed: %s (grid %d)\n", hipGetErrorString(e), grid);
}
```

Measured before the change: 4.635 ms.

## Precompute per-row RMS scales into LDS before GEMM phases; batch residual loads

```diff
diff --git a/kernel.hip b/kernel.hip
--- a/kernel.hip
+++ b/kernel.hip
@@ -15,6 +15,9 @@
 
 #ifndef PROBE
 #define PROBE 0
+#endif
+#ifndef ATT_VAR
+#define ATT_VAR 0
 #endif
 #ifndef DEBUG_CHECK
 #define DEBUG_CHECK 0
@@ -41,8 +44,9 @@
 constexpr size_t AR_QX = 0, AR_P = 64 * MiB, AR_OX = 128 * MiB, AR_HID = 0;
 constexpr size_t WS_END = WS_SSM_SS + 2 * (size_t)T * 64;
 
-constexpr int LDS_BYTES = 147456;
+constexpr int LDS_BYTES = 155648;
 constexpr int LDS_RED = 131072; constexpr int LDS_XB = 131072 + 8192;
+constexpr int LDS_RS = 131072 + 8192 + 256, RS_MAX_UNITS = 12;
 
 struct Args { const float* in[36]; float* out; unsigned char* ws; };
 typedef const __attribute__((address_space(4))) Args* KArgsP;
@@ -139,7 +143,7 @@
 __host__ __device__ __forceinline__ void stage_rc(int b, int& R, int& C) { const int st = b / 1024, sb = b % 1024, swz = sb ^ (((sb >> 9) & 1) << 5); R = (st >> 1) * 16 + swz / 64; C = (st & 1) * 32 + (swz % 64) / 2; }
 __host__ __device__ __forceinline__ int perm32(int rho) { const int n = rho >> 4, i = rho & 15; return 8 * (i >> 2) + 4 * n + (i & 3); }
 
-struct Unit { int pm, pn, bz; unsigned a_off, b_off; };
+struct Unit { int pm, pn, bz, ui; unsigned a_off, b_off; };
 
 struct StdSched {
     int nM, nN, nwg, G, c, lda, ldb;
@@ -211,6 +215,12 @@
 #define PG8_SCHED __builtin_amdgcn_sched_barrier(0)
     Unit cur, nxt; int ui = 0;
     if (!S.next(0, cur)) return;
+    cur.ui = 0;
+    if constexpr (Epi::HAS_RS) {
+        LAS float* rst = (LAS float*)(lds + LDS_RS);
+        for (int i = (tid >> 8); i < RS_MAX_UNITS; i += 2) { Unit uu; if (!S.next(i, uu)) break; const int row = uu.pm * 256 + (tid & 255); rst[i * 256 + (tid & 255)] = rsqrtf(ss_sum16(E.ss, row) * (1.f / D) + EPS); }
+        __syncthreads();
+    }
     f32x4 acc[2][2][4][2];
 #pragma unroll
     for (int a = 0; a < 2; ++a)
@@ -228,7 +238,7 @@
     PG8_STAGE(PG8_SB(1, 0), cB + kstep, voffB); PG8_STAGE(PG8_SA(1, 0), cA + kstep, voffA); PG8_STAGE(PG8_SB(1, 1), cB + hstepB + kstep, voffB);
     PG8_WAIT_V(6); PG8_BAR;
     for (;;) {
-        const bool has_next = S.next(ui + 1, nxt);
+        const bool has_next = S.next(ui + 1, nxt); nxt.ui = ui + 1;
         const char* nA = has_next ? (const char*)(Ab + nxt.a_off) : cA; const char* nB = has_next ? (const char*)(Bb + nxt.b_off) : cB;
         for (int t = 0; t < nt; t += 2) {
             const bool last = (t == nt - 2);
@@ -279,15 +289,15 @@
 typedef f32x4 (&AccRef)[2][2][4][2];
 
 struct EpiFfnUp {
-    static constexpr bool AFTER_DRAIN = false;
-    bf16_t* H; const float* ss;
+    static constexpr bool AFTER_DRAIN = false, HAS_RS = true;
+    bf16_t* H; const float* ss; const LAS float* rst;
     __device__ __forceinline__ void operator()(AccRef acc, const Unit& u, int wr, int wc, int fr, int fq) const {
 #pragma unroll
         for (int ai = 0; ai < 2; ++ai)
 #pragma unroll
             for (int m = 0; m < 4; ++m) {
                 const int row = u.pm * 256 + ai * 128 + wr * 64 + m * 16 + fr;
-                const float rs = rsqrtf(ss_sum16(ss, row) * (1.f / D) + EPS);
+                const float rs = rst[u.ui * 256 + ai * 128 + wr * 64 + m * 16 + fr];
                 f32x4 o[2];
 #pragma unroll
                 for (int n = 0; n < 2; ++n)
@@ -298,21 +308,28 @@
     }
 };
 struct EpiResid {
-    static constexpr bool AFTER_DRAIN = false;
+    static constexpr bool AFTER_DRAIN = false, HAS_RS = false;
     bf16_t* hb; float* ssn; float scale;
     __device__ __forceinline__ void operator()(AccRef acc, const Unit& u, int wr, int wc, int fr, int fq) const {
 #pragma unroll
-        for (int ai = 0; ai < 2; ++ai)
+        for (int ai = 0; ai < 2; ++ai) {
+            u32x4 ow[4][2];
+#pragma unroll
+            for (int m = 0; m < 4; ++m)
+#pragma unroll
+                for (int bj = 0; bj < 2; ++bj)
+                    ow[m][bj] = *(const u32x4*)(hb + (size_t)(u.pm * 256 + ai * 128 + wr * 64 + m * 16 + fr) * D + u.pn * 256 + bj * 128 + wc * 32 + 8 * fq);
+            __builtin_amdgcn_sched_barrier(0);
 #pragma unroll
             for (int m = 0; m < 4; ++m) {
                 const int row = u.pm * 256 + ai * 128 + wr * 64 + m * 16 + fr; float part = 0.f;
 #pragma unroll
                 for (int bj = 0; bj < 2; ++bj) {
                     const size_t idx = (size_t)row * D + u.pn * 256 + bj * 128 + wc * 32 + 8 * fq;
-                    const u32x4 ow = *(const u32x4*)(hb + idx);
+                    const u32x4 o4 = ow[m][bj];
                     f32x4 v0, v1;
-                    v0[0] = __uint_as_float(ow.x << 16); v0[1] = __uint_as_float(ow.x & 0xffff0000u); v0[2] = __uint_as_float(ow.y << 16); v0[3] = __uint_as_float(ow.y & 0xffff0000u);
-                    v1[0] = __uint_as_float(ow.z << 16); v1[1] = __uint_as_float(ow.z & 0xffff0000u); v1[2] = __uint_as_float(ow.w << 16); v1[3] = __uint_as_float(ow.w & 0xffff0000u);
+                    v0[0] = __uint_as_float(o4.x << 16); v0[1] = __uint_as_float(o4.x & 0xffff0000u); v0[2] = __uint_as_float(o4.y << 16); v0[3] = __uint_as_float(o4.y & 0xffff0000u);
+                    v1[0] = __uint_as_float(o4.z << 16); v1[1] = __uint_as_float(o4.z & 0xffff0000u); v1[2] = __uint_as_float(o4.w << 16); v1[3] = __uint_as_float(o4.w & 0xffff0000u);
                     v0 = v0 + acc[ai][bj][m][0] * scale; v1 = v1 + acc[ai][bj][m][1] * scale;
                     *(u32x4*)(hb + idx) = pack8(v0, v1);
                     part += (v0[0] * v0[0] + v0[1] * v0[1]) + (v0[2] * v0[2] + v0[3] * v0[3]) + (v1[0] * v1[0] + v1[1] * v1[1]) + (v1[2] * v1[2] + v1[3] * v1[3]);
@@ -320,11 +337,13 @@
                 part = fq_sum(part);
                 if (fq == 0) ssn[(size_t)row * 16 + u.pn * 4 + wc] = part;
             }
+            __builtin_amdgcn_sched_barrier(0);
+        }
     }
 };
 struct EpiWin {
-    static constexpr bool AFTER_DRAIN = false;
-    unsigned char* arp; const float* ss;
+    static constexpr bool AFTER_DRAIN = false, HAS_RS = true;
+    unsigned char* arp; const float* ss; const LAS float* rst;
     __device__ __forceinline__ void operator()(AccRef acc, const Unit& u, int wr, int wc, int fr, int fq) const {
         bf16_t* up = (bf16_t*)(arp + AR_UP); bf16_t* qb = (bf16_t*)(arp + AR_Q); bf16_t* kb = (bf16_t*)(arp + AR_K); bf16_t* vt = (bf16_t*)(arp + AR_VT);
         const int sel = u.pn >> 1;
@@ -333,7 +352,7 @@
 #pragma unroll
             for (int m = 0; m < 4; ++m) {
                 const int row = u.pm * 256 + ai * 128 + wr * 64 + m * 16 + fr;
-                float rs = rsqrtf(ss_sum16(ss, row) * (1.f / D) + EPS);
+                float rs = rst[u.ui * 256 + ai * 128 + wr * 64 + m * 16 + fr];
                 if (sel == 1) rs *= 0.125f * LOG2E;
                 const int b = row >> 13, t = row & (SEQ - 1);
 #pragma unroll
@@ -355,7 +374,7 @@
 };
 __device__ __forceinline__ float gelu_tanh(float x) { const float z = 0.7978845608028654f * (x + 0.044715f * x * x * x); return x * fast_rcp(1.f + fast_exp2(-2.f * LOG2E * z)); }
 struct EpiSsm2 {
-    static constexpr bool AFTER_DRAIN = false;
+    static constexpr bool AFTER_DRAIN = false, HAS_RS = false;
     bf16_t* yb;
     __device__ __forceinline__ void operator()(AccRef acc, const Unit& u, int wr, int wc, int fr, int fq) const {
         const int b = u.bz >> 5, g = u.bz & 31;
@@ -376,7 +395,7 @@
     }
 };
 struct EpiGlu {
-    static constexpr bool AFTER_DRAIN = false;
+    static constexpr bool AFTER_DRAIN = false, HAS_RS = false;
     bf16_t* mix; const float* bglu; float* ssq;
     __device__ __forceinline__ void operator()(AccRef acc, const Unit& u, int wr, int wc, int fr, int fq) const {
         const int c0 = u.pn * 128 + wc * 32 + 8 * fq;
@@ -400,15 +419,15 @@
     }
 };
 struct EpiWq {
-    static constexpr bool AFTER_DRAIN = false;
-    bf16_t* O; const float* ss; float mul;
+    static constexpr bool AFTER_DRAIN = false, HAS_RS = true;
+    bf16_t* O; const float* ss; float mul; const LAS float* rst;
     __device__ __forceinline__ void operator()(AccRef acc, const Unit& u, int wr, int wc, int fr, int fq) const {
 #pragma unroll
         for (int ai = 0; ai < 2; ++ai)
 #pragma unroll
             for (int m = 0; m < 4; ++m) {
                 const int row = u.pm * 256 + ai * 128 + wr * 64 + m * 16 + fr;
-                const float rs = rsqrtf(ss_sum16(ss, row) * (1.f / D) + EPS) * mul;
+                const float rs = rst[u.ui * 256 + ai * 128 + wr * 64 + m * 16 + fr] * mul;
 #pragma unroll
                 for (int bj = 0; bj < 2; ++bj)
                     *(u32x4*)(O + (size_t)row * D + u.pn * 256 + bj * 128 + wc * 32 + 8 * fq) = pack8(acc[ai][bj][m][0] * rs, acc[ai][bj][m][1] * rs);
@@ -416,7 +435,7 @@
     }
 };
 struct EpiWkv {
-    static constexpr bool AFTER_DRAIN = false;
+    static constexpr bool AFTER_DRAIN = false, HAS_RS = false;
     bf16_t *kx, *vxt;
     __device__ __forceinline__ void operator()(AccRef acc, const Unit& u, int wr, int wc, int fr, int fq) const {
         const size_t lo = (size_t)u.bz * 1024 * 1024;
@@ -439,7 +458,7 @@
     }
 };
 struct EpiSoftmax {
-    static constexpr bool AFTER_DRAIN = false;
+    static constexpr bool AFTER_DRAIN = false, HAS_RS = false;
     bf16_t* P; LAS float* red;
     __device__ __forceinline__ void operator()(AccRef acc, const Unit& u, int wr, int wc, int fr, int fq) const {
         const int b = u.bz >> 2, h = u.bz & 3;
@@ -493,7 +512,7 @@
     }
 };
 struct EpiNull {
-    static constexpr bool AFTER_DRAIN = false;
+    static constexpr bool AFTER_DRAIN = false, HAS_RS = false;
     float* sink;
     __device__ __forceinline__ void operator()(AccRef acc, const Unit& u, int wr, int wc, int fr, int fq) const {
         float t = 0.f;
@@ -509,7 +528,7 @@
     }
 };
 struct EpiPV {
-    static constexpr bool AFTER_DRAIN = false;
+    static constexpr bool AFTER_DRAIN = false, HAS_RS = false;
     bf16_t* O;
     __device__ __forceinline__ void operator()(AccRef acc, const Unit& u, int wr, int wc, int fr, int fq) const {
         const int b = u.bz >> 2, h = u.bz & 3;
@@ -525,7 +544,7 @@
     }
 };
 struct EpiSsm1 {
-    static constexpr bool AFTER_DRAIN = true;
+    static constexpr bool AFTER_DRAIN = true, HAS_RS = false;
     bf16_t* up; const float *lam_re, *lam_im, *log_dt;
     __device__ __forceinline__ void operator()(AccRef, const Unit&, int, int, int, int) const {}
     __device__ __forceinline__ void fused(AccRef acc, const Unit& u, int wr, int wc, int fr, int fq, LAS unsigned char* lds, int wid, int lane) const {
@@ -701,7 +720,6 @@
 #pragma unroll
         for (int kk = 0; kk < 2; ++kk) vfb[db * 2 + kk] = *(const LAS bf16x8*)(Vb + ((db + 4) * 16 + r) * AT_VROW + (((kk * 4 + g) ^ (r >> 1)) * 16));
     __builtin_amdgcn_sched_barrier(0);
-    __builtin_amdgcn_s_setprio(1);
 #pragma unroll
     for (int kk = 0; kk < 2; ++kk) {
 #pragma unroll
@@ -719,7 +737,6 @@
     { const short one = (short)0x3F80; const bf16x8 ones = {one, one, one, one, one, one, one, one};
 #pragma unroll
       for (int kk = 0; kk < 2; ++kk) { ol[0] = __builtin_amdgcn_mfma_f32_16x16x32_bf16(ones, pfr[0][kk], ol[0], 0, 0, 0); ol[1] = __builtin_amdgcn_mfma_f32_16x16x32_bf16(ones, pfr[1][kk], ol[1], 0, 0, 0); } }
-    __builtin_amdgcn_s_setprio(0);
     __builtin_amdgcn_sched_barrier(0);
 }
 
@@ -740,7 +757,6 @@
 #pragma unroll
         for (int ks = 0; ks < 2; ++ks) kfb[kb * 2 + ks] = *(const LAS bf16x8*)(Kb + (kb * 16 + r) * AT_KROW + (((8 + ks * 4 + g) ^ r) * 16));
     __builtin_amdgcn_sched_barrier(0);
-    __builtin_amdgcn_s_setprio(1);
 #pragma unroll
     for (int kb = 0; kb < 4; ++kb) s[0][kb] = __builtin_amdgcn_mfma_f32_16x16x32_bf16(kfa[kb * 2], qf[0][0], (f32x4){ci0, ci0, ci0, ci0}, 0, 0, 0);
     __builtin_amdgcn_sched_barrier(0);
@@ -752,7 +768,6 @@
     __builtin_amdgcn_sched_barrier(0);
 #pragma unroll
     for (int kb = 0; kb < 4; ++kb) s[1][kb] = __builtin_amdgcn_mfma_f32_16x16x32_bf16(kfb[kb * 2 + 1], qf[1][1], s[1][kb], 0, 0, 0);
-    __builtin_amdgcn_s_setprio(0);
     __builtin_amdgcn_sched_barrier(0);
     if (!far) {
         float badd[4][4];
@@ -793,7 +808,7 @@
     }
 }
 
-__device__ __forceinline__ void attn_qblock(int b, int h, int q0, float lam, LAS unsigned char* lds, const bf16_t* qbuf, const bf16_t* kbuf, const bf16_t* vT, bf16_t* mix, const float* bias_g) {
+__device__ __forceinline__ void attn_qblock(int b, int h, int q0, float lam, LAS unsigned char* lds, const bf16_t* qbuf, const bf16_t* kbuf, const bf16_t* vT, bf16_t* mix, const float* bias_g, bool var) {
     int tid = threadIdx.x; asm volatile("" : "+v"(tid));
     const int lane = tid & 63, w = __builtin_amdgcn_readfirstlane(tid >> 6), r = lane & 15, g = lane >> 4;
     const bool grpB = w >= 4;
@@ -841,7 +856,7 @@
         if (pf) {
 #pragma unroll
             for (int i = 0; i < 2; ++i) { kreg[i] = *(const u32x4*)(kbase + (size_t)(k0 + 64) * 512 + gk[i]); vreg[i] = *(const u32x4*)(vbase + (k0 + 64) + gv[i]); } }
-        const bool active = (k0 <= qw0 + 15);
+        const bool active = (k0 <= qw0 + 15) && !(ATT_VAR == 7 && var && w >= 4);
         if (grpB && pend) at_pv(lds + AT_V0 + prv * AT_VBUF, r, g, pfr, o, ol);
         if (active) at_qk_sm(lds + AT_K0 + cur * AT_KBUF, biasl, r, g, k0, qw0, qrow, cfar, qf, mrow, ol, o, pfr, kt == 0);
         if (!grpB && active) at_pv(lds + AT_V0 + cur * AT_VBUF, r, g, pfr, o, ol);
@@ -892,7 +907,7 @@
     for (int l = 0; l < DEPTH; ++l) {
         if (PROBE == 4) { for (int rep = 0; rep < 10; ++rep) GSYNC(); }
         for (int rep = 0; rep < (PROBE == 2 ? 2 : 1); ++rep)
-        { PH StdSched S; S.init(T, 2 * FF, G, bid, D, D); EpiFfnUp E{(bf16_t*)(ar + AR_HID), ssb + (size_t)(4 * l + 0) * T * 16};
+        { PH StdSched S; S.init(T, 2 * FF, G, bid, D, D); EpiFfnUp E{(bf16_t*)(ar + AR_HID), ssb + (size_t)(4 * l + 0) * T * 16, (const LAS float*)(lds + LDS_RS)};
           gemm_phase<EpiFfnUp, StdSched, true>(lds, hb, (const bf16_t*)(wl + W_GU1), D, D, D, S, E); }
         GSYNC();
         if (PROBE == 6) { PH StdSched S; S.init(T, D, G, bid, FF, FF); EpiNull E{(float*)(ws + WS_CTL + 20000)};
@@ -902,7 +917,7 @@
           gemm_phase<EpiResid, StdSched, true>(lds, (const bf16_t*)(ar + AR_HID), (const bf16_t*)(wl + W_D1), FF, FF, FF, S, E); }
         GSYNC();
         for (int rep = 0; rep < (PROBE == 3 ? 2 : 1); ++rep)
-        { PH StdSched S; S.init(T, 2048, G, bid, D, D); EpiWin E{ar, ssb + (size_t)(4 * l + 1) * T * 16};
+        { PH StdSched S; S.init(T, 2048, G, bid, D, D); EpiWin E{ar, ssb + (size_t)(4 * l + 1) * T * 16, (const LAS float*)(lds + LDS_RS)};
           gemm_phase<EpiWin, StdSched, true>(lds, hb, (const bf16_t*)(wl + W_IN), D, D, D, S, E); }
         GSYNC();
         for (int rep = 0; rep < (PROBE == 3 ? 2 : 1); ++rep)
@@ -920,13 +935,13 @@
           gemm_phase<EpiGlu, StdSched, true>(lds, (const bf16_t*)(ar + AR_Y), (const bf16_t*)(wl + W_GLU), 512, 512, 512, S, E); }
         GSYNC();
         { PH const float lam = smalls[l];
-          for (int rep = 0; rep < (PROBE == 1 ? 2 : 1); ++rep)
-          for (int uidx = bid; uidx < 512; uidx += G) {
+          for (int rep = 0; rep < ((PROBE == 1 || ATT_VAR) ? 2 : 1); ++rep)
+          for (int uidx = bid; uidx < 512; uidx += G) { const bool var = ATT_VAR && rep == 0;
               int bh = uidx >> 5, j = uidx & 31;
               if (G == 256) { bh = (bid & 7) + 8 * (uidx >> 8); j = bid >> 3; }
               const int b = bh >> 2, h = bh & 3;
-              attn_qblock(b, h, j * 128, lam, lds, (const bf16_t*)(ar + AR_Q), (const bf16_t*)(ar + AR_K), (const bf16_t*)(ar + AR_VT), (bf16_t*)(ar + AR_MIX), smalls + 16);
-              attn_qblock(b, h, (63 - j) * 128, lam, lds, (const bf16_t*)(ar + AR_Q), (const bf16_t*)(ar + AR_K), (const bf16_t*)(ar + AR_VT), (bf16_t*)(ar + AR_MIX), smalls + 16); }
+              attn_qblock(b, h, j * 128, lam, lds, (const bf16_t*)(ar + AR_Q), (const bf16_t*)(ar + AR_K), (const bf16_t*)(ar + AR_VT), (bf16_t*)(ar + AR_MIX), smalls + 16, var);
+              attn_qblock(b, h, (63 - j) * 128, lam, lds, (const bf16_t*)(ar + AR_Q), (const bf16_t*)(ar + AR_K), (const bf16_t*)(ar + AR_VT), (bf16_t*)(ar + AR_MIX), smalls + 16, var); }
           bf16_t* mix = (bf16_t*)(ar + AR_MIX); const float* sq = ssm_ss + (size_t)l * T * 16;
           for (int row = bid * 8 + wave; row < T; row += G * 8) { const float rs = rsqrtf(ss_sum16(sq, row) * (1.f / 512.f) + EPS);
               u32x4* p = (u32x4*)(mix + (size_t)row * D) + lane; u32x4 v = *p;
@@ -939,7 +954,7 @@
           gemm_phase<EpiResid, StdSched, true>(lds, (const bf16_t*)(ar + AR_MIX), (const bf16_t*)(wl + W_OUT), D, D, D, S, E); }
         GSYNC();
         for (int rep = 0; rep < (PROBE == 3 ? 2 : 1); ++rep)
-        { PH StdSched S; S.init(T, D, G, bid, D, D); EpiWq E{(bf16_t*)(ar + AR_QX), ssb + (size_t)(4 * l + 2) * T * 16, 0.0625f * LOG2E};
+        { PH StdSched S; S.init(T, D, G, bid, D, D); EpiWq E{(bf16_t*)(ar + AR_QX), ssb + (size_t)(4 * l + 2) * T * 16, 0.0625f * LOG2E, (const LAS float*)(lds + LDS_RS)};
           gemm_phase<EpiWq, StdSched, true>(lds, hb, (const bf16_t*)(wl + W_Q), D, D, D, S, E); }
         GSYNC();
         for (int rep = 0; rep < (PROBE == 3 ? 2 : 1); ++rep)
@@ -955,7 +970,7 @@
           gemm_phase<EpiResid, StdSched, true>(lds, (const bf16_t*)(ar + AR_OX), (const bf16_t*)(wl + W_O), D, D, D, S, E); }
         GSYNC();
         for (int rep = 0; rep < (PROBE == 2 ? 2 : 1); ++rep)
-        { PH StdSched S; S.init(T, 2 * FF, G, bid, D, D); EpiFfnUp E{(bf16_t*)(ar + AR_HID), ssb + (size_t)(4 * l + 3) * T * 16};
+        { PH StdSched S; S.init(T, 2 * FF, G, bid, D, D); EpiFfnUp E{(bf16_t*)(ar + AR_HID), ssb + (size_t)(4 * l + 3) * T * 16, (const LAS float*)(lds + LDS_RS)};
           gemm_phase<EpiFfnUp, StdSched, true>(lds, hb, (const bf16_t*)(wl + W_GU2), D, D, D, S, E); }
         GSYNC();
         if (PROBE == 6) { PH StdSched S; S.init(T, D, G, bid, FF, FF); EpiNull E{(float*)(ws + WS_CTL + 20000)};
```

New measurement: 4.478 ms. 1.04x faster.
